# Performance work log

Hardware: AMD Instinct MI355X
Metric: run time of the kernel (lower is better)

## Reference

```python
"""Hybrid decoder layer (DEPTH layers, here 1): parallel head groups (Hymba-style) mixing an
RWKV-7 time-mixing group and a sliding-window GQA group with attention sinks, T5 relative
position bias and QK-norm, followed by a dense SwiGLU FFN. Both sub-layers are pre-RMSNorm
and adaLN-modulated (shift, scale, gate) by a per-sequence conditioning vector c.

Inputs:  x (BATCH, SEQ, D_MODEL) float32, c (BATCH, D_MODEL) float32, plus parameters.
Output:  (BATCH, SEQ, D_MODEL).
"""
import math
import jax, jax.numpy as jnp
from jax import lax

D_MODEL = 1024
BATCH = 4
SEQ = 8192
DEPTH = 1

HEAD_DIM = 64
RWKV_HEADS = 8
RWKV_W = RWKV_HEADS * HEAD_DIM
DECAY_LORA = 64
AAA_LORA = 64
GATE_LORA = 128
RWKV_COLS = 3 * RWKV_W + DECAY_LORA + AAA_LORA + GATE_LORA
RWKV_GN_EPS = 64e-5
N_Q_HEADS = 8
N_KV_HEADS = 2
GQA_GROUP = N_Q_HEADS // N_KV_HEADS
ATT_Q_W = N_Q_HEADS * HEAD_DIM
ATT_KV_W = N_KV_HEADS * HEAD_DIM
ATT_COLS = ATT_Q_W + 2 * ATT_KV_W
WINDOW = 128
ATT_BLOCK = 128
ATT_SCALE = 1.0 / math.sqrt(HEAD_DIM)
NUM_BUCKETS = 32
MAX_DISTANCE = 128
MIX_W = RWKV_W + ATT_Q_W
IN_COLS = RWKV_COLS + ATT_COLS
D_FF = ((8 * D_MODEL // 3 + 255) // 256) * 256
N_MOD = 6
NORM_EPS = 1e-6
NEG_INF = -1e30


def rmsnorm(x, g):
    x = x.astype(jnp.float32)
    return x * lax.rsqrt(jnp.mean(x * x, axis=-1, keepdims=True) + NORM_EPS) * g


def token_shift(t):
    return jnp.pad(t, ((0, 0), (1, 0), (0, 0)))[:, :-1]


def t5_bucket(n):
    max_exact = NUM_BUCKETS // 2
    is_small = n < max_exact
    n_f = jnp.maximum(n, 1).astype(jnp.float32)
    large = max_exact + (jnp.log(n_f / max_exact) / math.log(MAX_DISTANCE / max_exact)
                         * (NUM_BUCKETS - max_exact)).astype(jnp.int32)
    large = jnp.minimum(large, NUM_BUCKETS - 1)
    return jnp.where(is_small, n, large)


def rwkv7_group(p, rwkv_mu, w0, w_lora_up, a0, a_lora_up, g_lora_up, k_k, k_a, r_k, lnx_g, lnx_b):
    B, S, _ = p.shape
    p = p + (token_shift(p) - p) * rwkv_mu
    o = 0
    r = p[..., o:o + RWKV_W]; o += RWKV_W
    k = p[..., o:o + RWKV_W]; o += RWKV_W
    v = p[..., o:o + RWKV_W]; o += RWKV_W
    xw = p[..., o:o + DECAY_LORA]; o += DECAY_LORA
    xa = p[..., o:o + AAA_LORA]; o += AAA_LORA
    xg = p[..., o:o + GATE_LORA]

    w = -jax.nn.softplus(-(w0 + jnp.tanh(xw) @ w_lora_up)) - 0.5
    decay = jnp.exp(-jnp.exp(w))
    a = jax.nn.sigmoid(a0 + xa @ a_lora_up)
    g = jax.nn.sigmoid(xg) @ g_lora_up

    hs = (B, S, RWKV_HEADS, HEAD_DIM)
    kk = (k * k_k).reshape(hs)
    kk = kk / jnp.maximum(jnp.linalg.norm(kk, axis=-1, keepdims=True), 1e-12)
    k = k * (1.0 + (a - 1.0) * k_a)

    r_h, k_h, v_h = r.reshape(hs), k.reshape(hs), v.reshape(hs)
    a_h = a.reshape(hs)
    tm = lambda t: jnp.transpose(t, (1, 0, 2, 3)).astype(jnp.float32)
    xs = (tm(r_h), tm(decay.reshape(hs)), tm(k_h), tm(v_h), tm(-kk), tm(kk * a_h))

    def step(state, inp):
        r_t, w_t, k_t, v_t, a_t, b_t = inp
        sa = jnp.einsum('bhij,bhj->bhi', state, a_t)
        state = (state * w_t[:, :, None, :] + sa[..., None] * b_t[:, :, None, :]
                 + v_t[..., None] * k_t[:, :, None, :])
        return state, jnp.einsum('bhij,bhj->bhi', state, r_t)

    s0 = jnp.zeros((B, RWKV_HEADS, HEAD_DIM, HEAD_DIM), jnp.float32)
    _, y = lax.scan(step, s0, xs)
    y = jnp.transpose(y, (1, 0, 2, 3))

    mu = jnp.mean(y, axis=-1, keepdims=True)
    var = jnp.mean(jnp.square(y - mu), axis=-1, keepdims=True)
    y = ((y - mu) * lax.rsqrt(var + RWKV_GN_EPS)).reshape(B, S, RWKV_W) * lnx_g + lnx_b
    bonus = jnp.sum(r_h * k_h * r_k, axis=-1, keepdims=True) * v_h
    return (y + bonus.reshape(B, S, RWKV_W)) * g


def swa_group(p, q_norm_g, k_norm_g, sinks, rel_bias):
    B, S, _ = p.shape
    nb = S // ATT_BLOCK
    q = p[..., :ATT_Q_W].reshape(B, S, N_KV_HEADS, GQA_GROUP, HEAD_DIM)
    k = p[..., ATT_Q_W:ATT_Q_W + ATT_KV_W].reshape(B, S, N_KV_HEADS, HEAD_DIM)
    v = p[..., ATT_Q_W + ATT_KV_W:].reshape(B, S, N_KV_HEADS, HEAD_DIM)
    q = rmsnorm(q, q_norm_g).reshape(B, nb, ATT_BLOCK, N_KV_HEADS, GQA_GROUP, HEAD_DIM)
    k = rmsnorm(k, k_norm_g)

    def windows(t):
        t = jnp.pad(t, ((0, 0), (ATT_BLOCK, 0), (0, 0), (0, 0)))
        t = t.reshape(B, nb + 1, ATT_BLOCK, N_KV_HEADS, HEAD_DIM)
        return jnp.concatenate([t[:, :-1], t[:, 1:]], axis=2)

    kw, vw = windows(k), windows(v.astype(jnp.float32))
    logits = jnp.einsum('bnqhgd,bnkhd->bnhgqk', q, kw) * ATT_SCALE

    qi = jnp.arange(ATT_BLOCK)[:, None]
    kj = jnp.arange(2 * ATT_BLOCK)[None, :]
    dist = qi + ATT_BLOCK - kj
    bias = rel_bias[t5_bucket(jnp.maximum(dist, 0))]
    bias = jnp.transpose(bias, (2, 0, 1)).reshape(N_KV_HEADS, GQA_GROUP, ATT_BLOCK, 2 * ATT_BLOCK)
    key_pos = jnp.arange(nb)[:, None, None] * ATT_BLOCK - ATT_BLOCK + kj[None]
    valid = ((dist >= 0) & (dist < WINDOW))[None] & (key_pos >= 0)
    logits = jnp.where(valid[None, :, None, None], logits + bias.astype(jnp.float32), NEG_INF)

    sink = jnp.broadcast_to(sinks.reshape(N_KV_HEADS, GQA_GROUP, 1, 1).astype(jnp.float32),
                            logits.shape[:-1] + (1,))
    probs = jax.nn.softmax(jnp.concatenate([logits, sink], axis=-1), axis=-1)[..., :-1]
    out = jnp.einsum('bnhgqk,bnkhd->bnqhgd', probs, vw)
    return out.reshape(B, S, ATT_Q_W)


def setup_inputs(seed: int = 0) -> dict:
    key = jax.random.key(seed)
    ks = jax.random.split(key, 32)
    f = jnp.float32
    nrm = lambda i, shape, s: jax.random.normal(ks[i], shape, f) * s
    return {
        "x": nrm(0, (BATCH, SEQ, D_MODEL), 1.0),
        "c": nrm(1, (BATCH, D_MODEL), 1.0),
        "w_ada": nrm(2, (D_MODEL, N_MOD * D_MODEL), 0.5 * D_MODEL ** -0.5),
        "b_ada": nrm(3, (N_MOD * D_MODEL,), 0.01),
        "norm1_g": 1.0 + nrm(4, (D_MODEL,), 0.02),
        "w_in": nrm(5, (D_MODEL, IN_COLS), D_MODEL ** -0.5),
        "rwkv_mu": jax.random.uniform(ks[6], (RWKV_COLS,), f),
        "w0": nrm(7, (RWKV_W,), 0.5),
        "w_lora_up": nrm(8, (DECAY_LORA, RWKV_W), 0.5 * DECAY_LORA ** -0.5),
        "a0": nrm(9, (RWKV_W,), 0.1),
        "a_lora_up": nrm(10, (AAA_LORA, RWKV_W), 0.5 * AAA_LORA ** -0.5),
        "g_lora_up": nrm(11, (GATE_LORA, RWKV_W), GATE_LORA ** -0.5),
        "k_k": 0.85 + nrm(12, (RWKV_W,), 0.02),
        "k_a": 1.0 + nrm(13, (RWKV_W,), 0.02),
        "r_k": nrm(14, (RWKV_HEADS, HEAD_DIM), 0.1),
        "lnx_g": 1.0 + nrm(15, (RWKV_W,), 0.02),
        "lnx_b": nrm(16, (RWKV_W,), 0.01),
        "q_norm_g": 1.0 + nrm(17, (HEAD_DIM,), 0.02),
        "k_norm_g": 1.0 + nrm(18, (HEAD_DIM,), 0.02),
        "sinks": nrm(19, (N_Q_HEADS,), 0.5),
        "rel_bias": nrm(20, (NUM_BUCKETS, N_Q_HEADS), 0.5),
        "w_out": nrm(21, (MIX_W, D_MODEL), MIX_W ** -0.5),
        "norm2_g": 1.0 + nrm(22, (D_MODEL,), 0.02),
        "w_gate": nrm(23, (D_MODEL, D_FF), D_MODEL ** -0.5),
        "w_up": nrm(24, (D_MODEL, D_FF), D_MODEL ** -0.5),
        "w_down": nrm(25, (D_FF, D_MODEL), D_FF ** -0.5),
    }


def reference(x, c, w_ada, b_ada, norm1_g, w_in, rwkv_mu, w0, w_lora_up, a0, a_lora_up,
              g_lora_up, k_k, k_a, r_k, lnx_g, lnx_b, q_norm_g, k_norm_g, sinks, rel_bias,
              w_out, norm2_g, w_gate, w_up, w_down):
    out_dtype = x.dtype
    h_res = x.astype(jnp.float32)
    mod = jax.nn.silu(c.astype(jnp.float32)) @ w_ada + b_ada
    shift1, scale1, gate1, shift2, scale2, gate2 = [m[:, None, :] for m in jnp.split(mod, N_MOD, axis=-1)]

    for _ in range(DEPTH):
        h = rmsnorm(h_res, norm1_g) * (1.0 + scale1) + shift1
        proj = h @ w_in
        y_rwkv = rwkv7_group(proj[..., :RWKV_COLS], rwkv_mu, w0, w_lora_up, a0, a_lora_up,
                             g_lora_up, k_k, k_a, r_k, lnx_g, lnx_b)
        y_att = swa_group(proj[..., RWKV_COLS:], q_norm_g, k_norm_g, sinks, rel_bias)
        mix = jnp.concatenate([y_rwkv, y_att], axis=-1) @ w_out
        h_res = h_res + gate1 * mix
        h2 = rmsnorm(h_res, norm2_g) * (1.0 + scale2) + shift2
        ffn = (jax.nn.silu(h2 @ w_gate) * (h2 @ w_up)) @ w_down
        h_res = h_res + gate2 * ffn

    return h_res.astype(out_dtype)
```

## Files before the change

### kernel.hip

```cpp
#include <hip/hip_runtime.h>
#include <hip/hip_cooperative_groups.h>
#include <cstdio>
#include <cstdint>
#include <cstring>
namespace pg8 {
#define PG8_LAS __attribute__((address_space(3)))
typedef unsigned short bf16_t;
typedef short bf16x8 __attribute__((ext_vector_type(8)));
typedef float f32x4 __attribute__((ext_vector_type(4)));
typedef unsigned u32x4 __attribute__((ext_vector_type(4)));
constexpr int BM = 256, BK = 64, HALF = 128, HTB = HALF * BK * 2  , STAGE_BYTES = 8 * HTB, NXCD = 8, WGM = 8;

__host__ __device__ __forceinline__ int lds_byte(int r, int c) { const int st = (r >> 4) * 2 + (c >> 5), rr = r & 15, cc = c & 31, ob = rr * 64 + cc * 2; return st * 1024 + (ob ^ (((ob >> 9) & 1) << 5)); }
__host__ __device__ __forceinline__ void stage_rc(int b, int& R, int& C) { const int st = b / 1024, sb = b % 1024, swz = sb ^ (((sb >> 9) & 1) << 5); R = (st >> 1) * 16 + swz / 64; C = (st & 1) * 32 + (swz % 64) / 2; }
__host__ __device__ __forceinline__ int perm32(int rho) { const int n = rho >> 4, i = rho & 15; return 8 * (i >> 2) + 4 * n + (i & 3); }

struct Unit { int pm, pn; };
struct Gemm { const bf16_t* A; const bf16_t* Bt; int M, N, K, pad; size_t bstride; };

struct StaticOrder {
    int nM, nN, nwg, G, c, wgm;
    __host__ __device__ void init(int M, int N, int G_, int c_, int wgm_ = WGM) { nM = M / BM; nN = N / BM; nwg = nM * nN; G = G_; c = c_; wgm = wgm_; }
    __host__ __device__ bool next(int i, Unit& u) const {
        const long L = (long)i * G + c; if (L >= nwg) return false;
        int wgid = (int)L; { const int q = nwg / NXCD, r = nwg % NXCD, xcd = wgid % NXCD, off = wgid / NXCD; wgid = (xcd < r ? xcd * (q + 1) : r * (q + 1) + (xcd - r) * q) + off; }
        const int nig = wgm * nN, gid = wgid / nig, fm = gid * wgm, gsz = (nM - fm) < wgm ? (nM - fm) : wgm;
        u.pm = fm + ((wgid % nig) % gsz); u.pn = (wgid % nig) / gsz; return true;
    }
    __device__ __forceinline__ void a_ready(const Unit&) const {}
    __device__ __forceinline__ void done(const Unit&) const {}
};

__device__ __forceinline__ unsigned cvt_pk_bf16(float lo, float hi) { unsigned r; asm volatile("v_cvt_pk_bf16_f32 %0, %1, %2" : "=v"(r) : "v"(lo), "v"(hi)); return r; }
template <class Epi, class Sched, bool ALIGN_EPI = false, bool SP2 = false>
__device__ __forceinline__ void gemm_phase(PG8_LAS unsigned char* lds, const Gemm g, const Sched& S, const Epi& E, const int wv) {
    int lane__; asm volatile("v_mbcnt_lo_u32_b32 %0, -1, 0\n\tv_mbcnt_hi_u32_b32 %0, -1, %0" : "=v"(lane__)); const int tid_ = wv * 64 + lane__;
    const int tid = tid_, wid = __builtin_amdgcn_readfirstlane(tid >> 6), lane = tid & 63, wr = wid >> 2, wc = wid & 3, fr = lane & 15, fq = lane >> 4;
    const int K = g.K, nt = K / BK;
    unsigned voffA[2], voffB[2];
#pragma unroll
    for (int i = 0; i < 2; ++i) { int R, C; stage_rc(tid * 16 + i * 8192, R, C); const int Rb = Epi::PERM ? ((R & ~31) + perm32(R & 31)) : R;
        voffA[i] = (unsigned)(R * K + C) * 2u; voffB[i] = (unsigned)(Rb * K + C) * 2u; }
    const size_t kstep = (size_t)(BK * 2);
    const size_t hstep = (size_t)HALF * K * 2;
    const size_t tstep = 2 * hstep;
    const unsigned ldsw = (unsigned)wid * 1024u;
    const int aoff = lds_byte(wr * 64 + fr, fq * 8), boff = lds_byte(wc * 32 + fr, fq * 8);
#define PG8_SA(b, h) (((b) * 2 + (h)) * HTB)
#define PG8_SB(b, h) ((4 + (b) * 2 + (h)) * HTB)
#define PG8_STAGE(bufoff, gbase, voff) do { _Pragma("unroll") for (int _i = 0; _i < 2; ++_i) \
        __builtin_amdgcn_global_load_lds((const unsigned*)((const char*)(gbase) + (voff)[_i]), (PG8_LAS unsigned*)(lds + (bufoff) + ldsw + _i * 8192), 16, 0, 0); } while (0)
#define PG8_LDA(dst, b, h) do { _Pragma("unroll") for (int m = 0; m < 4; ++m) _Pragma("unroll") for (int k = 0; k < 2; ++k) dst[m][k] = *(const PG8_LAS bf16x8*)(lds + PG8_SA(b, h) + aoff + m * 2048 + k * 1024); } while (0)
#define PG8_LDB(dst, b, h) do { _Pragma("unroll") for (int n = 0; n < 2; ++n) _Pragma("unroll") for (int k = 0; k < 2; ++k) dst[n][k] = *(const PG8_LAS bf16x8*)(lds + PG8_SB(b, h) + boff + n * 2048 + k * 1024); } while (0)
#define PG8_MMA(ai, bj, At, Bt) do { __builtin_amdgcn_s_setprio(1); _Pragma("unroll") for (int m = 0; m < 4; ++m) _Pragma("unroll") for (int n = 0; n < 2; ++n) _Pragma("unroll") for (int k = 0; k < 2; ++k) \
        acc[ai][bj][m][n] = __builtin_amdgcn_mfma_f32_16x16x32_bf16(Bt[n][k], At[m][k], acc[ai][bj][m][n], 0, 0, 0); __builtin_amdgcn_s_setprio(0); } while (0)
#define PG8_WAIT_V(n) asm volatile("s_waitcnt vmcnt(" #n ")" ::: "memory")
#define PG8_WAIT_L(n) asm volatile("s_waitcnt lgkmcnt(" #n ")" ::: "memory")
#define PG8_BAR __builtin_amdgcn_s_barrier()
#define PG8_SCHED __builtin_amdgcn_sched_barrier(0)
    Unit cur, nxt; int ui = 0;
    if (!S.next(0, cur)) return;
    f32x4 acc[2][2][4][2];
#pragma unroll
    for (int a = 0; a < 2; ++a)
#pragma unroll
        for (int b = 0; b < 2; ++b)
#pragma unroll
            for (int m = 0; m < 4; ++m)
#pragma unroll
                for (int n = 0; n < 2; ++n) acc[a][b][m][n] = (f32x4){0.f, 0.f, 0.f, 0.f};
    bf16x8 At[4][2], B0[2][2], B1[2][2];
    const char* cA = (const char*)g.A + (size_t)cur.pm * tstep; const char* cB = (const char*)g.Bt + (size_t)cur.pn * tstep + (size_t)(cur.pm >> 5) * g.bstride;
    S.a_ready(cur);
    if constexpr (SP2) {
        PG8_STAGE(PG8_SB(0, 0), cB, voffB); PG8_STAGE(PG8_SB(0, 1), cB + hstep, voffB); PG8_STAGE(PG8_SA(0, 0), cA, voffA); PG8_STAGE(PG8_SA(0, 1), cA + hstep, voffA);
        if (wr == 1) PG8_BAR;
        PG8_WAIT_V(2); PG8_BAR;
        PG8_STAGE(PG8_SB(1, 0), cB + kstep, voffB); PG8_STAGE(PG8_SA(1, 0), cA + kstep, voffA); PG8_STAGE(PG8_SB(1, 1), cB + hstep + kstep, voffB);
        PG8_WAIT_V(6); PG8_BAR;
    } else {
        PG8_STAGE(PG8_SB(0, 0), cB, voffB); PG8_STAGE(PG8_SA(0, 0), cA, voffA); PG8_STAGE(PG8_SB(0, 1), cB + hstep, voffB); PG8_STAGE(PG8_SA(0, 1), cA + hstep, voffA);
        if (wr == 1) PG8_BAR;
        PG8_WAIT_V(4); PG8_BAR;
        PG8_STAGE(PG8_SB(1, 0), cB + kstep, voffB); PG8_STAGE(PG8_SA(1, 0), cA + kstep, voffA); PG8_STAGE(PG8_SB(1, 1), cB + hstep + kstep, voffB);
        PG8_WAIT_V(6); PG8_BAR;
    }
    for (;;) {
        const bool has_next = S.next(ui + 1, nxt);
        const char* nA = has_next ? (const char*)g.A + (size_t)nxt.pm * tstep : cA; const char* nB = has_next ? (const char*)g.Bt + (size_t)nxt.pn * tstep + (size_t)(nxt.pm >> 5) * g.bstride : cB;
        for (int t = 0; t < nt; t += 2) {
            const bool last = (t == nt - 2);
            const char* a1 = cA + (size_t)(t + 1) * kstep;
            const char* a2 = last ? nA : cA + (size_t)(t + 2) * kstep; const char* b2 = last ? nB : cB + (size_t)(t + 2) * kstep;
            const char* a3 = a2 + kstep; const char* b3 = b2 + kstep;
            if (last && has_next) S.a_ready(nxt);
            if constexpr (SP2) {
            PG8_LDB(B0, 0, 0); PG8_LDB(B1, 0, 1); PG8_SCHED; PG8_LDA(At, 0, 0); PG8_STAGE(PG8_SA(1, 1), a1 + hstep, voffA);
            PG8_WAIT_V(8); PG8_WAIT_L(0); PG8_BAR; PG8_MMA(0, 0, At, B0); PG8_MMA(0, 1, At, B1); PG8_BAR; PG8_SCHED;
            PG8_LDA(At, 0, 1); PG8_STAGE(PG8_SB(0, 0), b2, voffB); PG8_STAGE(PG8_SB(0, 1), b2 + hstep, voffB); PG8_STAGE(PG8_SA(0, 0), a2, voffA);
            PG8_WAIT_V(8); PG8_WAIT_L(0); PG8_BAR; PG8_MMA(1, 0, At, B0); PG8_MMA(1, 1, At, B1); PG8_BAR; PG8_SCHED;
            PG8_LDB(B0, 1, 0); PG8_LDB(B1, 1, 1); PG8_SCHED; PG8_LDA(At, 1, 0); PG8_STAGE(PG8_SA(0, 1), a2 + hstep, voffA);
            PG8_WAIT_V(8); PG8_WAIT_L(0); PG8_BAR; PG8_MMA(0, 0, At, B0); PG8_MMA(0, 1, At, B1); PG8_BAR; PG8_SCHED;
            PG8_LDA(At, 1, 1); PG8_STAGE(PG8_SB(1, 0), b3, voffB); PG8_STAGE(PG8_SB(1, 1), b3 + hstep, voffB); PG8_STAGE(PG8_SA(1, 0), a3, voffA);
            PG8_WAIT_V(8); PG8_WAIT_L(0); PG8_BAR; PG8_MMA(1, 0, At, B0); PG8_MMA(1, 1, At, B1); PG8_BAR; PG8_SCHED;
            } else {
            PG8_LDB(B0, 0, 0); PG8_SCHED; PG8_LDA(At, 0, 0); PG8_STAGE(PG8_SA(1, 1), a1 + hstep, voffA);
            PG8_WAIT_L(8); PG8_BAR; PG8_WAIT_L(0); PG8_MMA(0, 0, At, B0); PG8_BAR; PG8_SCHED;
            PG8_LDB(B1, 0, 1); PG8_STAGE(PG8_SB(0, 0), b2, voffB);
            PG8_BAR; PG8_WAIT_L(0); PG8_MMA(0, 1, At, B1); PG8_BAR;
            PG8_LDA(At, 0, 1); PG8_STAGE(PG8_SA(0, 0), a2, voffA);
            PG8_BAR; PG8_WAIT_L(0); PG8_MMA(1, 0, At, B0); PG8_BAR; PG8_SCHED;
            PG8_STAGE(PG8_SB(0, 1), b2 + hstep, voffB);
            PG8_WAIT_V(6); PG8_BAR; PG8_MMA(1, 1, At, B1); PG8_BAR;
            PG8_LDB(B0, 1, 0); PG8_SCHED; PG8_LDA(At, 1, 0); PG8_STAGE(PG8_SA(0, 1), a2 + hstep, voffA);
            PG8_WAIT_L(8); PG8_BAR; PG8_WAIT_L(0); PG8_MMA(0, 0, At, B0); PG8_BAR; PG8_SCHED;
            PG8_LDB(B1, 1, 1); PG8_STAGE(PG8_SB(1, 0), b3, voffB);
            PG8_BAR; PG8_WAIT_L(0); PG8_MMA(0, 1, At, B1); PG8_BAR;
            PG8_LDA(At, 1, 1); PG8_STAGE(PG8_SA(1, 0), a3, voffA);
            PG8_BAR; PG8_WAIT_L(0); PG8_MMA(1, 0, At, B0); PG8_BAR; PG8_SCHED;
            PG8_STAGE(PG8_SB(1, 1), b3 + hstep, voffB);
            PG8_WAIT_V(6); PG8_BAR; PG8_MMA(1, 1, At, B1); PG8_BAR;
            }
        }
        if constexpr (ALIGN_EPI) { if (wr == 0) PG8_BAR; }
        if constexpr (!Epi::AFTER_DRAIN) { E(acc, cur, wr, wc, fr, fq); S.done(cur); }
        if (!has_next) break;
#pragma unroll
        for (int a = 0; a < 2; ++a)
#pragma unroll
            for (int b = 0; b < 2; ++b)
#pragma unroll
                for (int m = 0; m < 4; ++m)
#pragma unroll
                    for (int n = 0; n < 2; ++n) acc[a][b][m][n] = (f32x4){0.f, 0.f, 0.f, 0.f};
        cur = nxt; cA = nA; cB = nB; ++ui;
        if constexpr (ALIGN_EPI) { if (wr == 1) PG8_BAR; }
    }
    PG8_WAIT_V(0);
    if constexpr (!ALIGN_EPI) { if (wr == 0) PG8_BAR; }
    PG8_BAR;
    if constexpr (Epi::AFTER_DRAIN) { E.fused(acc, cur, wr, wc, fr, fq, lds, wid, lane); S.done(cur); }
#undef PG8_SA
#undef PG8_SB
#undef PG8_STAGE
#undef PG8_LDA
#undef PG8_LDB
#undef PG8_MMA
#undef PG8_WAIT_V
#undef PG8_WAIT_L
#undef PG8_BAR
#undef PG8_SCHED
}
}

constexpr int BATCH = 4, SEQ = 8192, NTOK = BATCH * SEQ, DM = 1024, INC = 2560, RW = 512, RCOLS = 1792, DFF = 2816, NMOD = 6 * DM;
constexpr float NORM_EPS = 1e-6f, GN_EPS = 64e-5f;
typedef unsigned short bf16;
typedef float f32x4 __attribute__((ext_vector_type(4)));
typedef unsigned u32x4 __attribute__((ext_vector_type(4)));
typedef unsigned u32x2 __attribute__((ext_vector_type(2)));
#define LAS __attribute__((address_space(3)))

typedef float f32x2_t __attribute__((ext_vector_type(2))); typedef __bf16 bf16x2_t __attribute__((ext_vector_type(2)));
__device__ __forceinline__ unsigned pk2(float lo, float hi) { f32x2_t v = {lo, hi}; bf16x2_t b = __builtin_convertvector(v, bf16x2_t); return __builtin_bit_cast(unsigned, b); }
__device__ __forceinline__ unsigned f2bf(float f) { return pk2(f, 0.f) & 0xffffu; }
__device__ __forceinline__ int lane_fresh() { int l; asm volatile("v_mbcnt_lo_u32_b32 %0, -1, 0\n\tv_mbcnt_hi_u32_b32 %0, -1, %0" : "=v"(l)); return l; }
__device__ __forceinline__ float bf2f(bf16 v) { return __builtin_bit_cast(float, (unsigned)v << 16); }
__device__ __forceinline__ float rows_sum(float v) {
    auto a = __builtin_amdgcn_permlane16_swap(__builtin_bit_cast(unsigned, v), __builtin_bit_cast(unsigned, v), false, false);
    v = __builtin_bit_cast(float, a[0]) + __builtin_bit_cast(float, a[1]);
    auto b = __builtin_amdgcn_permlane32_swap(__builtin_bit_cast(unsigned, v), __builtin_bit_cast(unsigned, v), false, false);
    return __builtin_bit_cast(float, b[0]) + __builtin_bit_cast(float, b[1]);
}
__device__ __forceinline__ float wave_sum(float v) {
#pragma unroll
    for (int o = 1; o < 64; o <<= 1) v += __shfl_xor(v, o);
    return v;
}
__device__ __forceinline__ float sigmoidf_(float x) { return 1.0f / (1.0f + expf(-x)); }
__device__ __forceinline__ float siluf_(float x) { return x / (1.0f + expf(-x)); }
__device__ __forceinline__ float softplusf_(float x) { return fmaxf(x, 0.f) + log1pf(expf(-fabsf(x))); }

__constant__ unsigned char T5B[128] = {0, 1, 2, 3, 4, 5, 6, 7, 8, 9, 10, 11, 12, 13, 14, 15, 16, 16, 16, 17, 17, 18, 18, 18, 19, 19, 19, 20, 20, 20, 20, 21, 21, 21, 21, 22, 22, 22, 22, 22, 23, 23, 23, 23, 23, 23, 24, 24, 24, 24, 24, 24, 25, 25, 25, 25, 25, 25, 25, 26, 26, 26, 26, 26, 26, 26, 26, 27, 27, 27, 27, 27, 27, 27, 27, 27, 27, 28, 28, 28, 28, 28, 28, 28, 28, 28, 28, 29, 29, 29, 29, 29, 29, 29, 29, 29, 29, 29, 29, 30, 30, 30, 30, 30, 30, 30, 30, 30, 30, 30, 30, 30, 30, 31, 31, 31, 31, 31, 31, 31, 31, 31, 31, 31, 31, 31, 31, 31};

constexpr size_t MiB = 1u << 20;
constexpr size_t WS_CTL = 0, CTL_ZERO_BYTES = 1 * MiB;
constexpr size_t WS_MOD = 256 * 1024;
constexpr size_t WS_SSQ = 512 * 1024;
constexpr size_t WS_CGU = 640 * 1024;
constexpr size_t WS_WIN = 2 * MiB;
constexpr size_t WS_WOUT = 22 * MiB;
constexpr size_t WS_WGU = 24 * MiB;
constexpr size_t WS_WDN = 68 * MiB;
constexpr size_t WS_C1 = 832 * 1024;
constexpr size_t WS_RSTD1 = 1 * MiB;
constexpr size_t WS_PAR = 768 * 1024;
constexpr int PO_MU = 0, PO_W0 = 1792, PO_A0 = 2304, PO_KK = 2816, PO_KA = 3328, PO_RK = 3840, PO_LG = 4352, PO_LB = 4864, PO_QG = 5376, PO_KG = 5440, PO_SINK = 5504, PO_RB = 5512, PO_N1 = 5768, PO_N2 = 6792;
constexpr size_t WS_LORA = 74 * MiB;
constexpr size_t WS_XB = 76 * MiB;
constexpr size_t WS_PROJ = 140 * MiB;
constexpr size_t WS_YMIX = 300 * MiB;
constexpr size_t WS_H2 = 364 * MiB;
constexpr size_t WS_PRE = 428 * MiB;
constexpr size_t WS_BON = 492 * MiB;
constexpr size_t WS_END = 494 * MiB;
#define XB_TMO      128
#define XB_XCNT(j)  (256  + 64 * (j))
#define XB_XSUB(j)  (1280 + 64 * (j))
#define XB_XGEN(j)  (2304 + 64 * (j))
#define XB_TOP      3328
#define XB_TOPGEN   3392
#define XCD_BAR_WORDS 3456
#define XB_SPIN_CAP (1u << 18)


__device__ __forceinline__ unsigned xb_ld(unsigned* p)              { return __hip_atomic_load(p, __ATOMIC_RELAXED, __HIP_MEMORY_SCOPE_AGENT); }
__device__ __forceinline__ unsigned xb_add(unsigned* p, unsigned v) { return __hip_atomic_fetch_add(p, v, __ATOMIC_RELAXED, __HIP_MEMORY_SCOPE_AGENT); }
__device__ __forceinline__ unsigned xb_xcc_id() { return (unsigned)__builtin_amdgcn_s_getreg((3 << 11) | 20) & 0xFu; }
#define XB_SPIN(cond, bar) do { unsigned _sp = 0; while (cond) { __builtin_amdgcn_s_sleep(1); \
    if ((++_sp & 255u) == 0u) { if (xb_ld(&(bar)[XB_TMO])) break; if (_sp > XB_SPIN_CAP) { atomicAdd(&(bar)[XB_TMO], 1u); break; } } } } while (0)

struct XcdBarrier {
    int wv;
    unsigned* bar; unsigned x;
    volatile LAS unsigned* st;
};

__device__ __forceinline__ XcdBarrier xcd_barrier_post(unsigned* bar, volatile LAS unsigned* st, int wv) {
    XcdBarrier b; b.wv = wv; b.bar = bar; b.x = xb_xcc_id(); b.st = st;
    if (wv == 0 && lane_fresh() == 0) (void)xb_add(&bar[XB_XCNT(b.x)], 1u);
    return b;
}
__device__ __forceinline__ void xcd_barrier_complete(unsigned* bar, unsigned x, unsigned& nloc, unsigned& nx) {
    const unsigned G = gridDim.x * gridDim.y * gridDim.z;
    unsigned sum, cnt, mine, sp = 0u;
    for (;;) {
        sum = 0u; cnt = 0u; mine = 0u;
#pragma unroll
        for (unsigned j = 0; j < 16; ++j) { const unsigned c = xb_ld(&bar[XB_XCNT(j)]); sum += c; cnt += (c > 0u) ? 1u : 0u; mine = (j == x) ? c : mine; }
        if (sum == G) break;
        __builtin_amdgcn_s_sleep(1);
        if ((++sp & 255u) == 0u) { if (xb_ld(&bar[XB_TMO])) break; if (sp > XB_SPIN_CAP) { atomicAdd(&bar[XB_TMO], 1u); break; } }
    }
    nloc = mine > 0u ? mine : 1u; nx = cnt > 0u ? cnt : 1u;
}

__device__ __forceinline__ void xcd_barrier(const XcdBarrier& b) {
    asm volatile("s_waitcnt vmcnt(0)" ::: "memory");
    __syncthreads();
    if (b.wv == 0 && lane_fresh() == 0) {
        unsigned* bar = b.bar;
        __builtin_amdgcn_s_waitcnt(0);
        unsigned nloc = b.st[0], nx = b.st[1];
        if (nloc == 0u) { xcd_barrier_complete(bar, b.x, nloc, nx); b.st[0] = nloc; b.st[1] = nx; }
        const unsigned old = xb_add(&bar[XB_XSUB(b.x)], 1u);
        const unsigned gen = old / nloc;
        if (old + 1u == (gen + 1u) * nloc) {
            __builtin_amdgcn_fence(__ATOMIC_RELEASE, "agent");
            asm volatile("s_waitcnt vmcnt(0)" ::: "memory");
            const unsigned og = xb_add(&bar[XB_TOP], 1u);
            const unsigned tg = og / nx;
            if (og + 1u == (tg + 1u) * nx) xb_add(&bar[XB_TOPGEN], 1u);
            else XB_SPIN(xb_ld(&bar[XB_TOPGEN]) == tg, bar);
            __builtin_amdgcn_fence(__ATOMIC_ACQUIRE, "agent");
            xb_add(&bar[XB_XGEN(b.x)], 1u);
            asm volatile("s_waitcnt vmcnt(0)" ::: "memory");
        } else {
            XB_SPIN(xb_ld(&bar[XB_XGEN(b.x)]) == gen, bar);
            __builtin_amdgcn_fence(__ATOMIC_ACQUIRE, "agent");
            asm volatile("s_waitcnt vmcnt(0)" ::: "memory");
        }
    }
    __syncthreads();
}
using pg8::Unit;
struct EpiStoreBf16 {
    static constexpr bool PERM = true, AFTER_DRAIN = false;
    bf16* O; int ldc; int pad;
    __device__ __forceinline__ void operator()(const f32x4 (&acc)[2][2][4][2], const Unit& u, int wr, int wc, int fr, int fq) const {
        const int row0 = u.pm * 256 + wr * 64 + fr, col0 = u.pn * 256 + wc * 32 + 8 * fq;
#pragma unroll
        for (int ai = 0; ai < 2; ++ai)
#pragma unroll
            for (int m = 0; m < 4; ++m) { bf16* rowp = O + (size_t)(row0 + ai * 128 + m * 16) * ldc + col0;
#pragma unroll
                for (int bj = 0; bj < 2; ++bj) { const f32x4 v0 = acc[ai][bj][m][0], v1 = acc[ai][bj][m][1]; u32x4 w;
                    w.x = pg8::cvt_pk_bf16(v0[0], v0[1]); w.y = pg8::cvt_pk_bf16(v0[2], v0[3]); w.z = pg8::cvt_pk_bf16(v1[0], v1[1]); w.w = pg8::cvt_pk_bf16(v1[2], v1[3]);
                    *(u32x4*)(rowp + bj * 128) = w; } }
    }
};
struct EpiResid {
    static constexpr bool PERM = false, AFTER_DRAIN = false;
    const float* base; float* out; const float* gate;
    __device__ __forceinline__ void operator()(const f32x4 (&acc)[2][2][4][2], const Unit& u, int wr, int wc, int fr, int fq) const {
        const int b = u.pm >> 5, col0 = u.pn * 256 + wc * 32 + 4 * fq;
#pragma unroll
        for (int bj = 0; bj < 2; ++bj)
#pragma unroll
            for (int n = 0; n < 2; ++n) { const f32x4 gv = *(const f32x4*)(gate + b * NMOD + col0 + bj * 128 + n * 16);
#pragma unroll
                for (int ai = 0; ai < 2; ++ai)
#pragma unroll
                    for (int m = 0; m < 4; ++m) { const size_t off = (size_t)(u.pm * 256 + ai * 128 + wr * 64 + m * 16 + fr) * DM + col0 + bj * 128 + n * 16;
                        const f32x4 bs = *(const f32x4*)(base + off); *(f32x4*)(out + off) = bs + gv * acc[ai][bj][m][n]; } }
    }
};
struct EpiSwiglu {
    static constexpr bool PERM = true, AFTER_DRAIN = false;
    bf16* act;
    __device__ __forceinline__ void operator()(const f32x4 (&acc)[2][2][4][2], const Unit& u, int wr, int wc, int fr, int fq) const {
        const int row0 = u.pm * 256 + wr * 64 + fr, col0 = u.pn * 128 + wc * 32 + 8 * fq;
#pragma unroll
        for (int ai = 0; ai < 2; ++ai)
#pragma unroll
            for (int m = 0; m < 4; ++m) { const f32x4 g0 = acc[ai][0][m][0], g1 = acc[ai][0][m][1], u0 = acc[ai][1][m][0], u1 = acc[ai][1][m][1]; float r[8];
#pragma unroll
                for (int e = 0; e < 4; ++e) { r[e] = g0[e] * __builtin_amdgcn_rcpf(1.0f + __builtin_amdgcn_exp2f(-1.4426950408889634f * g0[e])) * u0[e]; r[4 + e] = g1[e] * __builtin_amdgcn_rcpf(1.0f + __builtin_amdgcn_exp2f(-1.4426950408889634f * g1[e])) * u1[e]; }
                u32x4 w; w.x = pg8::cvt_pk_bf16(r[0], r[1]); w.y = pg8::cvt_pk_bf16(r[2], r[3]); w.z = pg8::cvt_pk_bf16(r[4], r[5]); w.w = pg8::cvt_pk_bf16(r[6], r[7]);
                *(u32x4*)(act + (size_t)(row0 + ai * 128 + m * 16) * DFF + col0) = w; }
    }
};


struct EpiResidNorm {
    static constexpr bool PERM = false, AFTER_DRAIN = false;
    const float* base; float* out; const float* gate; bf16* hb; float* ssq;
    __device__ __forceinline__ void operator()(const f32x4 (&acc)[2][2][4][2], const Unit& u, int wr, int wc, int fr, int fq) const {
        const int b = u.pm >> 5, col0 = u.pn * 256 + wc * 32 + 4 * fq;
        f32x4 gv[2][2];
#pragma unroll
        for (int bj = 0; bj < 2; ++bj)
#pragma unroll
            for (int n = 0; n < 2; ++n) gv[bj][n] = *(const f32x4*)(gate + b * NMOD + col0 + bj * 128 + n * 16);
#pragma unroll
        for (int ai = 0; ai < 2; ++ai)
#pragma unroll
            for (int m = 0; m < 4; ++m) {
                const int row = u.pm * 256 + ai * 128 + wr * 64 + m * 16 + fr; float sq = 0.f;
#pragma unroll
                for (int bj = 0; bj < 2; ++bj)
#pragma unroll
                    for (int n = 0; n < 2; ++n) { const size_t off = (size_t)row * DM + col0 + bj * 128 + n * 16;
                        const f32x4 hv = *(const f32x4*)(base + off) + gv[bj][n] * acc[ai][bj][m][n];
                        *(f32x4*)(out + off) = hv;
                        u32x2 w; w.x = pg8::cvt_pk_bf16(hv[0], hv[1]); w.y = pg8::cvt_pk_bf16(hv[2], hv[3]); *(u32x2*)(hb + off) = w;
                        sq += (hv[0] * hv[0] + hv[1] * hv[1]) + (hv[2] * hv[2] + hv[3] * hv[3]); }
                sq += __shfl_xor(sq, 16); sq += __shfl_xor(sq, 32);
                if (fq == 0) atomicAdd(ssq + row, sq);
            }
    }
};
struct EpiSwigluNorm {
    static constexpr bool PERM = true, AFTER_DRAIN = false;
    bf16* act; const float* ssq; const float* cgu;
    __device__ __forceinline__ void operator()(const f32x4 (&acc)[2][2][4][2], const Unit& u, int wr, int wc, int fr, int fq) const {
        const int row0 = u.pm * 256 + wr * 64 + fr, col0 = u.pn * 128 + wc * 32 + 8 * fq, b = u.pm >> 5;
        const float* cg = cgu + (size_t)b * (2 * DFF) + u.pn * 256 + wc * 32 + 8 * fq;
        const f32x4 cg0 = *(const f32x4*)(cg), cg1 = *(const f32x4*)(cg + 4), cu0 = *(const f32x4*)(cg + 128), cu1 = *(const f32x4*)(cg + 132);
#pragma unroll
        for (int ai = 0; ai < 2; ++ai)
#pragma unroll
            for (int m = 0; m < 4; ++m) { const int row = row0 + ai * 128 + m * 16;
                const float rstd = 1.0f / sqrtf(ssq[row] * (1.f / DM) + NORM_EPS);
                const f32x4 g0 = acc[ai][0][m][0] * rstd + cg0, g1 = acc[ai][0][m][1] * rstd + cg1, u0 = acc[ai][1][m][0] * rstd + cu0, u1 = acc[ai][1][m][1] * rstd + cu1; float r[8];
#pragma unroll
                for (int e = 0; e < 4; ++e) { r[e] = g0[e] * __builtin_amdgcn_rcpf(1.0f + __builtin_amdgcn_exp2f(-1.4426950408889634f * g0[e])) * u0[e]; r[4 + e] = g1[e] * __builtin_amdgcn_rcpf(1.0f + __builtin_amdgcn_exp2f(-1.4426950408889634f * g1[e])) * u1[e]; }
                u32x4 w; w.x = pg8::cvt_pk_bf16(r[0], r[1]); w.y = pg8::cvt_pk_bf16(r[2], r[3]); w.z = pg8::cvt_pk_bf16(r[4], r[5]); w.w = pg8::cvt_pk_bf16(r[6], r[7]);
                __builtin_nontemporal_store(w, (u32x4*)(act + (size_t)row * DFF + col0)); }
    }
};

struct EpiResidNormB {
    static constexpr bool PERM = true, AFTER_DRAIN = false;
    const bf16* base; const float* gate; bf16* hb; float* ssq;
    __device__ __forceinline__ void operator()(const f32x4 (&acc)[2][2][4][2], const Unit& u, int wr, int wc, int fr, int fq) const {
        const int b = u.pm >> 5, col0 = u.pn * 256 + wc * 32 + 8 * fq;
        f32x4 gv[2][2];
#pragma unroll
        for (int bj = 0; bj < 2; ++bj)
#pragma unroll
            for (int n = 0; n < 2; ++n) gv[bj][n] = *(const f32x4*)(gate + b * NMOD + col0 + bj * 128 + n * 4);
#pragma unroll
        for (int ai = 0; ai < 2; ++ai)
#pragma unroll
            for (int m = 0; m < 4; ++m) {
                const int row = u.pm * 256 + ai * 128 + wr * 64 + m * 16 + fr; float sq = 0.f;
#pragma unroll
                for (int bj = 0; bj < 2; ++bj) { const size_t off = (size_t)row * DM + col0 + bj * 128;
                    const u32x4 xv = __builtin_nontemporal_load((const u32x4*)(base + off));
                    f32x4 x0, x1; x0[0] = __builtin_bit_cast(float, xv.x << 16); x0[1] = __builtin_bit_cast(float, xv.x & 0xffff0000u); x0[2] = __builtin_bit_cast(float, xv.y << 16); x0[3] = __builtin_bit_cast(float, xv.y & 0xffff0000u);
                    x1[0] = __builtin_bit_cast(float, xv.z << 16); x1[1] = __builtin_bit_cast(float, xv.z & 0xffff0000u); x1[2] = __builtin_bit_cast(float, xv.w << 16); x1[3] = __builtin_bit_cast(float, xv.w & 0xffff0000u);
                    const f32x4 h0 = x0 + gv[bj][0] * acc[ai][bj][m][0], h1 = x1 + gv[bj][1] * acc[ai][bj][m][1];
                    u32x4 w; w.x = pg8::cvt_pk_bf16(h0[0], h0[1]); w.y = pg8::cvt_pk_bf16(h0[2], h0[3]); w.z = pg8::cvt_pk_bf16(h1[0], h1[1]); w.w = pg8::cvt_pk_bf16(h1[2], h1[3]);
                    *(u32x4*)(hb + off) = w;
                    sq += ((h0[0] * h0[0] + h0[1] * h0[1]) + (h0[2] * h0[2] + h0[3] * h0[3])) + ((h1[0] * h1[0] + h1[1] * h1[1]) + (h1[2] * h1[2] + h1[3] * h1[3])); }
                sq += __shfl_xor(sq, 16); sq += __shfl_xor(sq, 32);
                if (fq == 0) atomicAdd(ssq + row, sq);
            }
    }
};
struct EpiFinalB {
    static constexpr bool PERM = true, AFTER_DRAIN = false;
    const bf16* hb; float* out; const float* gate;
    __device__ __forceinline__ void operator()(const f32x4 (&acc)[2][2][4][2], const Unit& u, int wr, int wc, int fr, int fq) const {
        const int b = u.pm >> 5, col0 = u.pn * 256 + wc * 32 + 8 * fq;
        f32x4 gv[2][2];
#pragma unroll
        for (int bj = 0; bj < 2; ++bj)
#pragma unroll
            for (int n = 0; n < 2; ++n) gv[bj][n] = *(const f32x4*)(gate + b * NMOD + col0 + bj * 128 + n * 4);
#pragma unroll
        for (int ai = 0; ai < 2; ++ai)
#pragma unroll
            for (int m = 0; m < 4; ++m) {
                const int row = u.pm * 256 + ai * 128 + wr * 64 + m * 16 + fr;
#pragma unroll
                for (int bj = 0; bj < 2; ++bj) { const size_t off = (size_t)row * DM + col0 + bj * 128;
                    const u32x4 hv = __builtin_nontemporal_load((const u32x4*)(hb + off));
                    f32x4 o0, o1;
                    o0[0] = __builtin_bit_cast(float, hv.x << 16); o0[1] = __builtin_bit_cast(float, hv.x & 0xffff0000u); o0[2] = __builtin_bit_cast(float, hv.y << 16); o0[3] = __builtin_bit_cast(float, hv.y & 0xffff0000u);
                    o1[0] = __builtin_bit_cast(float, hv.z << 16); o1[1] = __builtin_bit_cast(float, hv.z & 0xffff0000u); o1[2] = __builtin_bit_cast(float, hv.w << 16); o1[3] = __builtin_bit_cast(float, hv.w & 0xffff0000u);
                    __builtin_nontemporal_store(o0 + gv[bj][0] * acc[ai][bj][m][0], (f32x4*)(out + off)); __builtin_nontemporal_store(o1 + gv[bj][1] * acc[ai][bj][m][1], (f32x4*)(out + off + 4)); }
            }
    }
};

struct EpiStoreBf16Norm {
    static constexpr bool PERM = true, AFTER_DRAIN = false;
    bf16* O; const float* rstd; const float* cvec; int ldc; int pad;
    __device__ __forceinline__ void operator()(const f32x4 (&acc)[2][2][4][2], const Unit& u, int wr, int wc, int fr, int fq) const {
        const int row0 = u.pm * 256 + wr * 64 + fr, col0 = u.pn * 256 + wc * 32 + 8 * fq, b = u.pm >> 5;
        f32x4 cv[2][2];
#pragma unroll
        for (int bj = 0; bj < 2; ++bj)
#pragma unroll
            for (int n = 0; n < 2; ++n) cv[bj][n] = *(const f32x4*)(cvec + (size_t)b * ldc + col0 + bj * 128 + n * 4);
#pragma unroll
        for (int ai = 0; ai < 2; ++ai)
#pragma unroll
            for (int m = 0; m < 4; ++m) { const int row = row0 + ai * 128 + m * 16; const float rs = rstd[row]; bf16* rowp = O + (size_t)row * ldc + col0;
#pragma unroll
                for (int bj = 0; bj < 2; ++bj) { const f32x4 v0 = acc[ai][bj][m][0] * rs + cv[bj][0], v1 = acc[ai][bj][m][1] * rs + cv[bj][1]; u32x4 w;
                    w.x = pg8::cvt_pk_bf16(v0[0], v0[1]); w.y = pg8::cvt_pk_bf16(v0[2], v0[3]); w.z = pg8::cvt_pk_bf16(v1[0], v1[1]); w.w = pg8::cvt_pk_bf16(v1[2], v1[3]);
                    __builtin_nontemporal_store(w, (u32x4*)(rowp + bj * 128)); } }
    }
};

namespace cg = cooperative_groups;
struct Params {
    const float *x, *c, *w_ada, *b_ada, *norm1_g, *w_in, *rwkv_mu, *w0, *w_lora_up, *a0, *a_lora_up, *g_lora_up, *k_k, *k_a, *r_k, *lnx_g, *lnx_b,
                *q_norm_g, *k_norm_g, *sinks, *rel_bias, *w_out, *norm2_g, *w_gate, *w_up, *w_down;
    float* out; unsigned char* ws;
};
#define LDS_WAIT() asm volatile("s_waitcnt lgkmcnt(0)" ::: "memory")

__device__ __forceinline__ void p_mod(const Params& P, float* mod, float* lds, const int wv) {
    float (*sc)[64] = (float (*)[64])lds;
    const int tid = wv * 64 + lane_fresh();
    for (int it = blockIdx.x; it < 12 * 16; it += gridDim.x) {
        const int nb = it % 12, kc = it / 12;
        __syncthreads();
        if (tid < 256) { const int b = tid >> 6, k = tid & 63; sc[b][k] = siluf_(P.c[b * DM + kc * 64 + k]); }
        __syncthreads();
        const int n = nb * 512 + tid;
        float a0 = 0.f, a1 = 0.f, a2 = 0.f, a3 = 0.f;
#pragma unroll 8
        for (int k = 0; k < 64; ++k) { const float w = P.w_ada[(size_t)(kc * 64 + k) * NMOD + n]; a0 += sc[0][k] * w; a1 += sc[1][k] * w; a2 += sc[2][k] * w; a3 += sc[3][k] * w; }
        if (kc == 0) { const float bb = P.b_ada[n]; a0 += bb; a1 += bb; a2 += bb; a3 += bb; }
        atomicAdd(mod + 0 * NMOD + n, a0); atomicAdd(mod + 1 * NMOD + n, a1); atomicAdd(mod + 2 * NMOD + n, a2); atomicAdd(mod + 3 * NMOD + n, a3);
    }
}

__device__ __forceinline__ int rowmap(int n, int mode) { return mode == 0 ? n : ((n >> 7) * 256 + (mode == 2 ? 128 : 0) + (n & 127)); }
__device__ __forceinline__ void transpose_item(const float* W, int K, int N, bf16* WT, int mode, float* scr, int item, int lane) {
    const int nblk = N / 32, kb = item / nblk, nb = item % nblk, k0 = 64 * kb, n0 = 32 * nb;
#pragma unroll 8
    for (int i = 0; i < 32; ++i) { const int kk = 2 * i + (lane >> 5); scr[kk * 33 + (lane & 31)] = W[(size_t)(k0 + kk) * N + n0 + (lane & 31)]; }
    LDS_WAIT();
    const int c = lane & 7;
#pragma unroll
    for (int j = 0; j < 4; ++j) { const int n = (lane >> 3) + 8 * j; const float* s = scr + (8 * c) * 33 + n;
        u32x4 o; o.x = pk2(s[0 * 33], s[1 * 33]); o.y = pk2(s[2 * 33], s[3 * 33]); o.z = pk2(s[4 * 33], s[5 * 33]); o.w = pk2(s[6 * 33], s[7 * 33]);
        *(u32x4*)(WT + (size_t)rowmap(n0 + n, mode) * K + k0 + 8 * c) = o; }
    LDS_WAIT();
}
__device__ __forceinline__ void p_transposes(const Params& P, bf16* Win_t, bf16* Wout_t, bf16* Wgu_t, bf16* Wdn_t, bf16* WLT, bf16* ALT, bf16* GLT, float* lds, const int wv) {
    const int wave = wv, lane = lane_fresh();
    float* scr = lds + 1024 + wave * (64 * 33);
    constexpr int I_IN = (DM / 64) * (INC / 32), I_OUT = (DM / 64) * (DM / 32), I_G = (DM / 64) * (DFF / 32), I_DN = (DFF / 64) * (DM / 32);
    constexpr int I_L = (64 / 64) * (RW / 32), I_GL = (128 / 64) * (RW / 32);
    constexpr int NIT = I_OUT + I_DN + 2 * I_L + I_GL;
    for (int it = blockIdx.x * 8 + wave; it < NIT; it += gridDim.x * 8) {
        int r = it;
        if (r < I_OUT) { transpose_item(P.w_out, DM, DM, Wout_t, 0, scr, r, lane); continue; } r -= I_OUT;
        if (r < I_DN) { transpose_item(P.w_down, DFF, DM, Wdn_t, 0, scr, r, lane); continue; } r -= I_DN;
        if (r < I_L) { transpose_item(P.w_lora_up, 64, RW, WLT, 0, scr, r, lane); continue; } r -= I_L;
        if (r < I_L) { transpose_item(P.a_lora_up, 64, RW, ALT, 0, scr, r, lane); continue; } r -= I_L;
        transpose_item(P.g_lora_up, 128, RW, GLT, 0, scr, r, lane);
    }
}

__device__ __forceinline__ void p_modnorm(const float* src, const float* g, const float* mod, int shift_off, int scale_off, bf16* dst, const int wv) {
    const int wave = wv, lane = lane_fresh();
    for (int row = blockIdx.x * 8 + wave; row < NTOK; row += gridDim.x * 8) {
        const int b = row >> 13;
        const f32x4* xr = (const f32x4*)(src + (size_t)row * DM) + lane;
        f32x4 v[4]; float s = 0.f;
#pragma unroll
        for (int j = 0; j < 4; ++j) { v[j] = xr[64 * j]; s += (v[j].x * v[j].x + v[j].y * v[j].y) + (v[j].z * v[j].z + v[j].w * v[j].w); }
        const float rstd = 1.0f / sqrtf(wave_sum(s) * (1.f / DM) + NORM_EPS);
        unsigned long long* o8 = (unsigned long long*)(dst + (size_t)row * DM) + lane;
#pragma unroll
        for (int j = 0; j < 4; ++j) {
            const int col = 4 * lane + 256 * j;
            const f32x4 gg = *(const f32x4*)(g + col), sc = *(const f32x4*)(mod + b * NMOD + scale_off + col), sh = *(const f32x4*)(mod + b * NMOD + shift_off + col);
            const f32x4 o = v[j] * rstd * gg * (sc + 1.0f) + sh;
            o8[64 * j] = (unsigned long long)pk2(o.x, o.y) | ((unsigned long long)pk2(o.z, o.w) << 32);
        }
    }
}


__device__ __forceinline__ void fold_item(const float* W, int N, int NT, const float* g, const float* mod, int shift_off, int scale_off, bf16* WT, float* cvec, int mode, float* scr, int item, int lane) {
    constexpr int K = DM;
    const int nblk = N / 32, kb = item / nblk, nb = item % nblk, k0 = 64 * kb, n0 = 32 * nb;
#pragma unroll 8
    for (int i = 0; i < 32; ++i) { const int kk = 2 * i + (lane >> 5); scr[kk * 33 + (lane & 31)] = W[(size_t)(k0 + kk) * N + n0 + (lane & 31)]; }
    LDS_WAIT();
    const int c = lane & 7;
#pragma unroll 1
    for (int b = 0; b < 4; ++b) {
        const float* sc = mod + b * NMOD + scale_off + k0 + 8 * c;
        float G[8];
#pragma unroll
        for (int q = 0; q < 8; ++q) G[q] = g[k0 + 8 * c + q] * (1.0f + sc[q]);
#pragma unroll
        for (int j = 0; j < 4; ++j) { const int n = (lane >> 3) + 8 * j; const float* s = scr + (8 * c) * 33 + n;
            u32x4 o; o.x = pk2(s[0 * 33] * G[0], s[1 * 33] * G[1]); o.y = pk2(s[2 * 33] * G[2], s[3 * 33] * G[3]); o.z = pk2(s[4 * 33] * G[4], s[5 * 33] * G[5]); o.w = pk2(s[6 * 33] * G[6], s[7 * 33] * G[7]);
            *(u32x4*)(WT + (size_t)b * NT * K + (size_t)rowmap(n0 + n, mode) * K + k0 + 8 * c) = o; }
        const float* sh = mod + b * NMOD + shift_off + k0 + (lane >> 5) * 32;
        float a = 0.f;
#pragma unroll 8
        for (int q = 0; q < 32; ++q) a += sh[q] * scr[((lane >> 5) * 32 + q) * 33 + (lane & 31)];
        a += __shfl_xor(a, 32);
        if (lane < 32) atomicAdd(cvec + (size_t)b * NT + rowmap(n0 + lane, mode), a);
    }
    LDS_WAIT();
}
__device__ __forceinline__ void p_fold(const float* w_in, const float* w_gate, const float* w_up, const float* g1, const float* g2, const float* mod, bf16* Win_b, float* c1, bf16* Wgu_b, float* cgu, float* lds, const int wv) {
    const int wave = wv, lane = lane_fresh();
    float* scr = lds + 1024 + wave * (64 * 33);
    constexpr int I_G = (DM / 64) * (DFF / 32), I_IN = (DM / 64) * (INC / 32);
    for (int it = blockIdx.x * 8 + wave; it < 2 * I_G + I_IN; it += gridDim.x * 8) {
        if (it < I_G) fold_item(w_gate, DFF, 2 * DFF, g2, mod, 3 * DM, 4 * DM, Wgu_b, cgu, 1, scr, it, lane);
        else if (it < 2 * I_G) fold_item(w_up, DFF, 2 * DFF, g2, mod, 3 * DM, 4 * DM, Wgu_b, cgu, 2, scr, it - I_G, lane);
        else fold_item(w_in, INC, INC, g1, mod, 0, DM, Win_b, c1, 0, scr, it - 2 * I_G, lane);
    }
}
__device__ __forceinline__ void p_xb(const float* x, bf16* xb, float* rstd1, const int wv) {
    const int wave = wv, lane = lane_fresh();
    for (int row = blockIdx.x * 8 + wave; row < NTOK; row += gridDim.x * 8) {
        const f32x4* xr = (const f32x4*)(x + (size_t)row * DM) + lane;
        f32x4 v[4]; float s = 0.f;
#pragma unroll
        for (int j = 0; j < 4; ++j) { v[j] = __builtin_nontemporal_load(xr + 64 * j); s += (v[j].x * v[j].x + v[j].y * v[j].y) + (v[j].z * v[j].z + v[j].w * v[j].w); }
        s = wave_sum(s);
        if (lane == 0) rstd1[row] = 1.0f / sqrtf(s * (1.f / DM) + NORM_EPS);
        unsigned long long* o8 = (unsigned long long*)(xb + (size_t)row * DM) + lane;
#pragma unroll
        for (int j = 0; j < 4; ++j) o8[64 * j] = (unsigned long long)pk2(v[j].x, v[j].y) | ((unsigned long long)pk2(v[j].z, v[j].w) << 32);
    }
}

typedef short bf16x8 __attribute__((ext_vector_type(8)));
constexpr int LDA_ = 72;
constexpr int ARR = 64 * LDA_ * 2;
constexpr int O_NAT_A = 0, O_NAT_R = ARR, O_NAT_B = 2 * ARR, O_NAT_K = 3 * ARR, O_TR_A = 4 * ARR, O_TR_BH = 5 * ARR, O_TR_KH = 6 * ARR, O_TR_V = 7 * ARR;
constexpr int AABF_LD = 68;
constexpr int O_AABF = 8 * ARR, O_WT = O_AABF;
constexpr int O_AAK = O_AABF + 64 * AABF_LD * 4, O_U0T = O_NAT_K;
constexpr int O_ARB = O_AAK + ARR, O_ARK = O_ARB + ARR, O_TM = O_ARK + ARR, O_PT = O_TM + ARR;
constexpr int O_WSUM = O_PT + ARR, O_EGC = O_WSUM + 2048, O_RN = O_EGC + 256, O_PARX = O_RN + 256  , O_PAR = O_PARX + 512  , O_CHUNK_END = O_PAR + 8 * 2048;
static_assert(O_CHUNK_END <= 163840 - 1024, "chunk LDS map");

__device__ __forceinline__ f32x4 mm_tile(const LAS unsigned char* X, const LAS unsigned char* Y, int xa, int yb, int fr, int fq, f32x4 acc) {
#pragma unroll
    for (int ks = 0; ks < 2; ++ks) {
        const bf16x8 xf = *(const LAS bf16x8*)(X + ((xa + fr) * LDA_ + ks * 32 + fq * 8) * 2);
        const bf16x8 yf = *(const LAS bf16x8*)(Y + ((yb + fr) * LDA_ + ks * 32 + fq * 8) * 2);
        acc = __builtin_amdgcn_mfma_f32_16x16x32_bf16(xf, yf, acc, 0, 0, 0);
    }
    return acc;
}
__device__ __forceinline__ void st_tile_bf16(LAS unsigned char* Z, int xa, int yb, int fr, int fq, f32x4 acc) {
    u32x2 w; w.x = pk2(acc[0], acc[1]); w.y = pk2(acc[2], acc[3]);
    *(LAS u32x2*)(Z + ((yb + fr) * LDA_ + xa + 4 * fq) * 2) = w;
}
__device__ __forceinline__ float fexp(float x) { return __builtin_amdgcn_exp2f(x * 1.4426950408889634f); }
__device__ __forceinline__ float fsigmoid(float x) { return __builtin_amdgcn_rcpf(1.0f + fexp(-x)); }
__device__ __forceinline__ float ftanh(float x) { return 1.0f - 2.0f * __builtin_amdgcn_rcpf(1.0f + fexp(2.0f * x)); }
__device__ __forceinline__ float fsoftplus(float x) { return fmaxf(x, 0.f) + 0.6931471805599453f * __builtin_amdgcn_logf(1.0f + fexp(-fabsf(x))); }
template <int CTRL> __device__ __forceinline__ float dpp_mov(float v) { return __builtin_bit_cast(float, __builtin_amdgcn_update_dpp(0, __builtin_bit_cast(int, v), CTRL, 0xf, 0xf, true)); }
__device__ __forceinline__ float sum8(float v) { v += dpp_mov<0xB1>(v); v += dpp_mov<0x4E>(v); v += dpp_mov<0x141>(v); return v; }
__device__ __forceinline__ float bflo(unsigned u) { return __builtin_bit_cast(float, u << 16); }
__device__ __forceinline__ float bfhi(unsigned u) { return __builtin_bit_cast(float, u & 0xffff0000u); }
struct ChunkBufs { unsigned char *DG, *YI, *MQ, *H0; float* BON; const bf16 *WLT, *ALT, *GLT, *PRE; };

__device__ __forceinline__ void p_pre(const Params& P, const bf16* proj, bf16* PRE, const int wv) {
    const int lane = lane_fresh(), c0 = (lane & 31) * 8;
    const f32x4 m0 = *(const f32x4*)(P.rwkv_mu + 1536 + c0), m1 = *(const f32x4*)(P.rwkv_mu + 1536 + c0 + 4);
    for (int rp = blockIdx.x * 8 + wv; rp < NTOK / 2; rp += gridDim.x * 8) {
        const int row = rp * 2 + (lane >> 5);
        const bool first = (row & (SEQ - 1)) == 0;
        const u32x4 cu = *(const u32x4*)(proj + (size_t)row * INC + 1536 + c0);
        const u32x4 prv = *(const u32x4*)(proj + (size_t)(first ? row : row - 1) * INC + 1536 + c0);
        float v[8];
#pragma unroll
        for (int e = 0; e < 4; ++e) { const float c_lo = bflo(cu[e]), c_hi = bfhi(cu[e]), p_lo = first ? 0.f : bflo(prv[e]), p_hi = first ? 0.f : bfhi(prv[e]);
            const float mlo = (e < 2) ? m0[2 * e] : m1[2 * e - 4], mhi = (e < 2) ? m0[2 * e + 1] : m1[2 * e - 3];
            v[2 * e] = c_lo + (p_lo - c_lo) * mlo; v[2 * e + 1] = c_hi + (p_hi - c_hi) * mhi; }
        if (c0 < 64) {
#pragma unroll
            for (int e = 0; e < 8; ++e) v[e] = ftanh(v[e]); }
        else if (c0 >= 128) {
#pragma unroll
            for (int e = 0; e < 8; ++e) v[e] = fsigmoid(v[e]); }
        u32x4 o; o.x = pk2(v[0], v[1]); o.y = pk2(v[2], v[3]); o.z = pk2(v[4], v[5]); o.w = pk2(v[6], v[7]);
        *(u32x4*)(PRE + (size_t)row * 256 + c0) = o;
    }
}
struct RawLd { u32x4 xw, xa, k_c, k_p, r_c, r_p, v_c, v_p; bf16x8 wf0, wf1; };
__device__ __forceinline__ void chunk_issue(RawLd& R, const bf16* proj, const ChunkBufs& CB, int unit, int tid) {
    const int ch = unit & 127, h = (unit >> 7) & 7, b = unit >> 10, t = tid >> 3, kc = (tid & 7) * 8;
    const size_t row = (size_t)b * SEQ + ch * 64 + t, prow = (ch == 0 && t == 0) ? row : row - 1;
    const bf16* pc = proj + row * INC; const bf16* pp = proj + prow * INC;
    R.xw = *(const u32x4*)(CB.PRE + row * 256 + kc); R.xa = *(const u32x4*)(CB.PRE + row * 256 + 64 + kc);
    R.k_c = *(const u32x4*)(pc + 512 + h * 64 + kc); R.k_p = *(const u32x4*)(pp + 512 + h * 64 + kc);
    R.r_c = *(const u32x4*)(pc + h * 64 + kc); R.r_p = *(const u32x4*)(pp + h * 64 + kc); R.v_c = *(const u32x4*)(pc + 1024 + h * 64 + kc); R.v_p = *(const u32x4*)(pp + 1024 + h * 64 + kc);
    { const int wave = tid >> 6, lane = tid & 63; const bf16* Wt = ((wave >> 2) ? CB.ALT : CB.WLT) + (size_t)(h * 64 + (wave & 3) * 16 + (lane & 15)) * 64 + (lane >> 4) * 8; R.wf0 = *(const bf16x8*)(Wt); R.wf1 = *(const bf16x8*)(Wt + 32); }
}
__device__ __forceinline__ void p_chunkA(const Params& P, const bf16* proj, const ChunkBufs& CB, unsigned char* lds_, const int wv) {
    LAS unsigned char* L = (LAS unsigned char*)lds_;
    const int tid_ = wv * 64 + lane_fresh();
    const int tid = tid_, wave = wv, lane = tid & 63, fr = lane & 15, fq = lane >> 4;
    LAS float* wsum = (LAS float*)(L + O_WSUM);
    LAS float* egc = (LAS float*)(L + O_EGC);
    constexpr int O_XW = O_ARK, O_XA = O_TM, O_ZW = O_AABF, O_ZA = O_AAK, ZLD = 68, O_PB = O_ARK;
    constexpr int O_AABH = O_PT, O_TMT = O_NAT_A, O_ZT1 = O_NAT_B, O_ZT2 = O_NAT_K;
    constexpr int RLD = 72, O_RAWR = O_NAT_A, O_RAWK = O_RAWR + 65 * RLD * 2, O_RAWV = O_RAWK + 65 * RLD * 2;
    static_assert(O_RAWV + 65 * RLD * 2 <= O_TR_A, "raw staging fits the natural arrays");
    RawLd cur, nxt;
    {
        LAS float* par = (LAS float*)(L + O_PAR); const int c = tid_;
        par[0 * 512 + c] = P.rwkv_mu[c]; par[1 * 512 + c] = P.rwkv_mu[512 + c]; par[2 * 512 + c] = P.rwkv_mu[1024 + c]; par[3 * 512 + c] = P.r_k[c];
        par[4 * 512 + c] = P.w0[c]; par[5 * 512 + c] = P.a0[c]; par[6 * 512 + c] = P.k_k[c]; par[7 * 512 + c] = P.k_a[c];
    }
    if ((int)blockIdx.x < BATCH * 8 * 128) chunk_issue(cur, proj, CB, blockIdx.x, tid);
    for (int unit = blockIdx.x; unit < BATCH * 8 * 128; unit += gridDim.x) {
        const int ch = unit & 127, h = (unit >> 7) & 7, b = unit >> 10;
        const size_t rowbase = (size_t)b * SEQ + ch * 64;
        const int tidl_ = wv * 64 + lane_fresh();
        const int tid = tidl_, lane = tid & 63, fr = lane & 15, fq = lane >> 4;
        unsigned char* const uDG = CB.DG + (size_t)unit * 8192; unsigned char* const uYI = CB.YI + (size_t)unit * 8192; unsigned char* const uMQ = CB.MQ + (size_t)unit * 16384;
        __syncthreads();
        {
            const int t = tid >> 3, kc = (tid & 7) * 8;
            const bool first = (ch == 0 && t == 0);
            const u32x4 zero4 = (u32x4){0u, 0u, 0u, 0u};
            const u32x4 k_p = first ? zero4 : cur.k_p, r_p = first ? zero4 : cur.r_p, v_p = first ? zero4 : cur.v_p;
            *(LAS u32x4*)(L + O_XW + (t * LDA_ + kc) * 2) = cur.xw; *(LAS u32x4*)(L + O_XA + (t * LDA_ + kc) * 2) = cur.xa;
            {
                const int c0 = 512 + h * 64 + kc;
                const f32x4 m0 = *(const LAS f32x4*)(L + O_PAR + (1 * 512 + h * 64 + kc) * 4), m1 = *(const LAS f32x4*)(L + O_PAR + (1 * 512 + h * 64 + kc + 4) * 4), q0 = *(const LAS f32x4*)(L + O_PAR + (6 * 512 + h * 64 + kc) * 4), q1 = *(const LAS f32x4*)(L + O_PAR + (6 * 512 + h * 64 + kc + 4) * 4);
                float ss = 0.f;
#pragma unroll
                for (int e = 0; e < 4; ++e) { const float c_lo = bflo(cur.k_c[e]), c_hi = bfhi(cur.k_c[e]), p_lo = bflo(k_p[e]), p_hi = bfhi(k_p[e]);
                    const float mlo = (e < 2) ? m0[2 * e] : m1[2 * e - 4], mhi = (e < 2) ? m0[2 * e + 1] : m1[2 * e - 3], klo = (e < 2) ? q0[2 * e] : q1[2 * e - 4], khi = (e < 2) ? q0[2 * e + 1] : q1[2 * e - 3];
                    const float a = (c_lo + (p_lo - c_lo) * mlo) * klo, bq = (c_hi + (p_hi - c_hi) * mhi) * khi; ss += a * a + bq * bq; }
                ss = sum8(ss);
                if ((tid & 7) == 0) *(LAS float*)(L + O_RN + t * 4) = 1.0f / fmaxf(sqrtf(ss), 1e-12f);
            }
            *(LAS u32x4*)(L + O_RAWR + ((t + 1) * RLD + kc) * 2) = cur.r_c; *(LAS u32x4*)(L + O_RAWK + ((t + 1) * RLD + kc) * 2) = cur.k_c; *(LAS u32x4*)(L + O_RAWV + ((t + 1) * RLD + kc) * 2) = cur.v_c;
            if (t == 0) { *(LAS u32x4*)(L + O_RAWR + kc * 2) = r_p; *(LAS u32x4*)(L + O_RAWK + kc * 2) = k_p; *(LAS u32x4*)(L + O_RAWV + kc * 2) = v_p; }
        }
        const int j = lane, tg = wave, col = h * 64 + j;
        const size_t row0 = rowbase + tg * 8;
        __syncthreads();
        {
            const int which = wave >> 2, ct = wave & 3;
            const bf16x8 wf0 = cur.wf0, wf1 = cur.wf1;
            const LAS unsigned char* X = L + (which ? O_XA : O_XW);
#pragma unroll
            for (int tt = 0; tt < 4; ++tt) {
                f32x4 acc = (f32x4){0.f, 0.f, 0.f, 0.f};
                const bf16x8 x0 = *(const LAS bf16x8*)(X + ((tt * 16 + fr) * LDA_ + fq * 8) * 2), x1 = *(const LAS bf16x8*)(X + ((tt * 16 + fr) * LDA_ + 32 + fq * 8) * 2);
                acc = __builtin_amdgcn_mfma_f32_16x16x32_bf16(x0, wf0, acc, 0, 0, 0);
                acc = __builtin_amdgcn_mfma_f32_16x16x32_bf16(x1, wf1, acc, 0, 0, 0);
                *(LAS f32x4*)(L + (which ? O_ZA : O_ZW) + ((ct * 16 + fr) * ZLD + tt * 16 + 4 * fq) * 4) = acc;
            }
        }
        __syncthreads();
        if (unit + (int)gridDim.x < BATCH * 8 * 128) chunk_issue(nxt, proj, CB, unit + gridDim.x, tid);
        {
            float lw[8], kp[8], kk[8], bb[8], r[8], v[8];
            float pr_[9], pk_[9], pv_[9];
#pragma unroll
            for (int q = 0; q < 9; ++q) { pr_[q] = bf2f(*(const LAS unsigned short*)(L + O_RAWR + ((tg * 8 + q) * RLD + j) * 2)); pk_[q] = bf2f(*(const LAS unsigned short*)(L + O_RAWK + ((tg * 8 + q) * RLD + j) * 2)); pv_[q] = bf2f(*(const LAS unsigned short*)(L + O_RAWV + ((tg * 8 + q) * RLD + j) * 2)); }
            const LAS float* par = (const LAS float*)(L + O_PAR) + col;
            const float mur = par[0], muk = par[512], muv = par[1024], rk = par[1536], w0 = par[2048], a0 = par[2560], kkc = par[3072], kac = par[3584];
            const float nw0 = -1.4426950408889634f * w0, na0 = -1.4426950408889634f * a0, kc1 = 1.0f - kac;
            const f32x4 rn0 = *(const LAS f32x4*)(L + O_RN + (tg * 8) * 4), rn1 = *(const LAS f32x4*)(L + O_RN + (tg * 8 + 4) * 4);
            const f32x4 zw0 = *(const LAS f32x4*)(L + O_ZW + (j * ZLD + tg * 8) * 4), zw1 = *(const LAS f32x4*)(L + O_ZW + (j * ZLD + tg * 8 + 4) * 4);
            const f32x4 za0 = *(const LAS f32x4*)(L + O_ZA + (j * ZLD + tg * 8) * 4), za1 = *(const LAS f32x4*)(L + O_ZA + (j * ZLD + tg * 8 + 4) * 4);
#pragma unroll
            for (int tt = 0; tt < 8; ++tt) {
                const float zw = (tt < 4) ? zw0[tt & 3] : zw1[tt & 3], za = (tt < 4) ? za0[tt & 3] : za1[tt & 3];
                r[tt] = pr_[tt + 1] + (pr_[tt] - pr_[tt + 1]) * mur; v[tt] = pv_[tt + 1] + (pv_[tt] - pv_[tt + 1]) * muv;
                const float k = pk_[tt + 1] + (pk_[tt] - pk_[tt + 1]) * muk;
                lw[tt] = -0.8750387749145276f * __builtin_amdgcn_rcpf(1.0f + __builtin_amdgcn_exp2f(__builtin_fmaf(zw, -1.4426950408889634f, nw0)));
                const float a = __builtin_amdgcn_rcpf(1.0f + __builtin_amdgcn_exp2f(__builtin_fmaf(za, -1.4426950408889634f, na0)));
                kk[tt] = k * kkc * ((tt < 4) ? rn0[tt & 3] : rn1[tt & 3]);
                kp[tt] = k * __builtin_fmaf(a, kac, kc1);
                bb[tt] = kk[tt] * a;
                *(LAS float*)(L + O_PB + ((tg * 8 + tt) * ZLD + j) * 4) = r[tt] * kp[tt] * rk;
            }
            float gl[8]; float s = 0.f;
#pragma unroll
            for (int tt = 0; tt < 8; ++tt) { s += lw[tt]; gl[tt] = s; }
            wsum[tg * 64 + j] = s;
            __syncthreads();
            { const int t = tid >> 3, kc = (tid & 7) * 8;
              const f32x4 b0 = *(const LAS f32x4*)(L + O_PB + (t * ZLD + kc) * 4), b1 = *(const LAS f32x4*)(L + O_PB + (t * ZLD + kc + 4) * 4);
              const float bs = sum8(((b0[0] + b0[1]) + (b0[2] + b0[3])) + ((b1[0] + b1[1]) + (b1[2] + b1[3])));
              if ((tid & 7) == 0) CB.BON[(rowbase + t) * 8 + h] = bs; }
            float off = 0.f, tot = 0.f;
#pragma unroll
            for (int g = 0; g < 8; ++g) { const float ws = wsum[g * 64 + j]; tot += ws; if (g < tg) off += ws; }
            const float etot = __builtin_amdgcn_exp2f(tot);
            if (tg == 0) egc[j] = etot;
            u32x4 tA, tBH, tKH, tV;
            float e_prev = __builtin_amdgcn_exp2f(off);
#pragma unroll
            for (int tp = 0; tp < 4; ++tp) {
                float At[2], Rt[2], Bt[2], Kt[2], Bh[2], Kh[2];
#pragma unroll
                for (int u = 0; u < 2; ++u) { const int tt = 2 * tp + u;
                    const float e_i = __builtin_amdgcn_exp2f(off + gl[tt]), e_n = __builtin_amdgcn_rcpf(e_i);
                    At[u] = -kk[tt] * e_prev; Rt[u] = r[tt] * e_i; Bt[u] = bb[tt] * e_n; Kt[u] = kp[tt] * e_n; Bh[u] = Bt[u] * etot; Kh[u] = Kt[u] * etot; e_prev = e_i; }
                const unsigned pa = pk2(At[0], At[1]), pr = pk2(Rt[0], Rt[1]), pb = pk2(Bt[0], Bt[1]), pk_ = pk2(Kt[0], Kt[1]);
                const int t0 = tg * 8 + 2 * tp;
                *(LAS unsigned short*)(L + O_NAT_A + (t0 * LDA_ + j) * 2) = (unsigned short)pa; *(LAS unsigned short*)(L + O_NAT_A + ((t0 + 1) * LDA_ + j) * 2) = (unsigned short)(pa >> 16);
                *(LAS unsigned short*)(L + O_NAT_R + (t0 * LDA_ + j) * 2) = (unsigned short)pr; *(LAS unsigned short*)(L + O_NAT_R + ((t0 + 1) * LDA_ + j) * 2) = (unsigned short)(pr >> 16);
                *(LAS unsigned short*)(L + O_NAT_B + (t0 * LDA_ + j) * 2) = (unsigned short)pb; *(LAS unsigned short*)(L + O_NAT_B + ((t0 + 1) * LDA_ + j) * 2) = (unsigned short)(pb >> 16);
                *(LAS unsigned short*)(L + O_NAT_K + (t0 * LDA_ + j) * 2) = (unsigned short)pk_; *(LAS unsigned short*)(L + O_NAT_K + ((t0 + 1) * LDA_ + j) * 2) = (unsigned short)(pk_ >> 16);
                tA[tp] = pa; tBH[tp] = pk2(Bh[0], Bh[1]); tKH[tp] = pk2(Kh[0], Kh[1]); tV[tp] = pk2(v[2 * tp], v[2 * tp + 1]);
            }
            *(LAS u32x4*)(L + O_TR_A + (j * LDA_ + tg * 8) * 2) = tA;
            *(LAS u32x4*)(L + O_TR_BH + (j * LDA_ + tg * 8) * 2) = tBH;
            *(LAS u32x4*)(L + O_TR_KH + (j * LDA_ + tg * 8) * 2) = tKH;
            *(LAS u32x4*)(L + O_TR_V + (j * LDA_ + tg * 8) * 2) = tV;
        }
        __syncthreads();
#define FRAG(arr, row, ks) (*(const LAS bf16x8*)(lbase + (unsigned)((arr) + (row) * (LDA_ * 2) + (ks) * 64)))
        unsigned lbase = (unsigned)(uintptr_t)L + (unsigned)((fr * LDA_ + fq * 8) * 2); asm volatile("" : "+v"(lbase));
#define MM2(x0, x1, y0, y1, c) __builtin_amdgcn_mfma_f32_16x16x32_bf16(x1, y1, __builtin_amdgcn_mfma_f32_16x16x32_bf16(x0, y0, c, 0, 0, 0), 0, 0, 0)
        const f32x4 zacc = (f32x4){0.f, 0.f, 0.f, 0.f};
        if (wave == 0) {
            {
                bf16x8 xb_[4][2], ya_[4][2];
#pragma unroll
                for (int I = 0; I < 4; ++I)
#pragma unroll
                    for (int ks = 0; ks < 2; ++ks) { xb_[I][ks] = FRAG(O_NAT_B, I * 16, ks); ya_[I][ks] = FRAG(O_NAT_A, I * 16, ks); }
#pragma unroll
                for (int I = 0; I < 4; ++I) { f32x4 d_ = MM2(xb_[I][0], xb_[I][1], ya_[I][0], ya_[I][1], zacc);
#pragma unroll
                    for (int r = 0; r < 4; ++r) d_[r] = (4 * fq + r < fr) ? d_[r] : 0.f;
                    *(LAS f32x4*)(L + O_AABF + ((I * 16 + fr) * AABF_LD + I * 16 + 4 * fq) * 4) = d_; }
            }
            LDS_WAIT();
            const int blk = lane >> 4, c = lane & 15;
            const LAS float* A = (const LAS float*)(L + O_AABF) + (16 * blk) * AABF_LD + 16 * blk;
            f32x4 ar[16][4];
#pragma unroll
            for (int r = 1; r < 16; ++r)
#pragma unroll
                for (int k = 0; k < 4; ++k) if (4 * k < r) ar[r][k] = *(const LAS f32x4*)(A + r * AABF_LD + 4 * k);
            float x[16];
            x[0] = (c == 0) ? 1.f : 0.f;
#pragma unroll
            for (int r = 1; r < 16; ++r) {
                float a0 = (r == c) ? 1.f : 0.f, a1 = 0.f;
#pragma unroll
                for (int q = 0; q < r; ++q) { if (q & 1) a1 += ar[r][q >> 2][q & 3] * x[q]; else a0 += ar[r][q >> 2][q & 3] * x[q]; }
                x[r] = a0 + a1;
            }
#pragma unroll
            for (int r = 0; r < 16; r += 2) { const unsigned pr = pk2(x[r], x[r + 1]);
                *(LAS unsigned short*)(L + O_TM + ((16 * blk + r) * LDA_ + 16 * blk + c) * 2) = (unsigned short)(pr & 0xffffu); *(LAS unsigned short*)(L + O_TM + ((16 * blk + r + 1) * LDA_ + 16 * blk + c) * 2) = (unsigned short)(pr >> 16); }
        } else if (wave != 4) {
            const int v_ = (wave < 4) ? wave - 1 : wave - 2, p = 1 + (v_ >> 1), o = v_ & 1;
            const int oX = (p & 1) ? O_NAT_K : O_NAT_B, oY = (p >> 1) ? O_NAT_R : O_NAT_A;
            const int tA = o, tB = 3 - o, s1 = o ? 1 : 3;
            bf16x8 xf[4][2], yf[2][2];
#pragma unroll
            for (int ks = 0; ks < 2; ++ks) { xf[0][ks] = FRAG(oX, 0, ks); xf[1][ks] = FRAG(oX, 16, ks); xf[2][ks] = FRAG(oX, 32, ks); xf[3][ks] = FRAG(oX, s1 * 16, ks); yf[0][ks] = FRAG(oY, tA * 16, ks); yf[1][ks] = FRAG(oY, tB * 16, ks); }
            f32x4 acc[5]; int tts[5], sts[5];
            acc[0] = MM2(xf[0][0], xf[0][1], yf[0][0], yf[0][1], zacc); tts[0] = tA; sts[0] = 0;
            acc[1] = o ? MM2(xf[3][0], xf[3][1], yf[0][0], yf[0][1], zacc) : MM2(xf[3][0], xf[3][1], yf[1][0], yf[1][1], zacc); tts[1] = o ? tA : tB; sts[1] = s1;
            acc[2] = MM2(xf[0][0], xf[0][1], yf[1][0], yf[1][1], zacc); tts[2] = tB; sts[2] = 0;
            acc[3] = MM2(xf[1][0], xf[1][1], yf[1][0], yf[1][1], zacc); tts[3] = tB; sts[3] = 1;
            acc[4] = MM2(xf[2][0], xf[2][1], yf[1][0], yf[1][1], zacc); tts[4] = tB; sts[4] = 2;
            const int oZ = (p == 1) ? O_AAK : ((p == 2) ? O_ARB : O_ARK);
#pragma unroll
            for (int k = 0; k < 5; ++k) {
                const int t = tts[k] * 16 + fr, s0 = sts[k] * 16 + 4 * fq;
#pragma unroll
                for (int r = 0; r < 4; ++r) { const bool keep = (p < 2) ? (s0 + r < t) : (s0 + r <= t); acc[k][r] = keep ? acc[k][r] : 0.f; }
                st_tile_bf16(L + oZ, sts[k] * 16, tts[k] * 16, fr, fq, acc[k]);
            }
            st_tile_bf16(L + oZ, (o ? 2 : 1) * 16, (o ? 1 : 0) * 16, fr, fq, zacc); st_tile_bf16(L + oZ, (o ? 3 : 2) * 16, (o ? 1 : 0) * 16, fr, fq, zacc); st_tile_bf16(L + oZ, 3 * 16, (o ? 2 : 0) * 16, fr, fq, zacc);
        } else {
            bf16x8 xf[3][2], yf[3][2];
#pragma unroll
            for (int ks = 0; ks < 2; ++ks)
#pragma unroll
                for (int q = 0; q < 3; ++q) { xf[q][ks] = FRAG(O_NAT_B, q * 16, ks); yf[q][ks] = FRAG(O_NAT_A, (q + 1) * 16, ks); }
            f32x4 acc[6];
            acc[0] = MM2(xf[0][0], xf[0][1], yf[0][0], yf[0][1], zacc);
            acc[1] = MM2(xf[0][0], xf[0][1], yf[1][0], yf[1][1], zacc); acc[2] = MM2(xf[1][0], xf[1][1], yf[1][0], yf[1][1], zacc);
            acc[3] = MM2(xf[0][0], xf[0][1], yf[2][0], yf[2][1], zacc); acc[4] = MM2(xf[1][0], xf[1][1], yf[2][0], yf[2][1], zacc); acc[5] = MM2(xf[2][0], xf[2][1], yf[2][0], yf[2][1], zacc);
            st_tile_bf16(L + O_AABH, 0, 16, fr, fq, acc[0]);
            st_tile_bf16(L + O_AABH, 0, 32, fr, fq, acc[1]); st_tile_bf16(L + O_AABH, 16, 32, fr, fq, acc[2]);
            st_tile_bf16(L + O_AABH, 0, 48, fr, fq, acc[3]); st_tile_bf16(L + O_AABH, 16, 48, fr, fq, acc[4]); st_tile_bf16(L + O_AABH, 32, 48, fr, fq, acc[5]);
        }
        __syncthreads();
        asm volatile("" : "+v"(lbase));
        {
            const int isU = wave >> 2, ct = wave & 3;
            const int oXo = isU ? O_U0T : O_WT;
            u32x2 tii[4], ab[6]; f32x4 R_[4];
#pragma unroll
            for (int I = 0; I < 4; ++I) tii[I] = *(const LAS u32x2*)(L + O_TM + ((16 * I + fr) * LDA_ + 16 * I + 4 * fq) * 2);
            if (isU) {
                bf16x8 vf[2], af[4][2];
#pragma unroll
                for (int ks = 0; ks < 2; ++ks) { vf[ks] = FRAG(O_TR_V, ct * 16, ks);
#pragma unroll
                    for (int I = 0; I < 4; ++I) af[I][ks] = FRAG(O_AAK, I * 16, ks); }
#pragma unroll
                for (int I = 0; I < 4; ++I) R_[I] = MM2(af[I][0], af[I][1], vf[0], vf[1], zacc);
            } else {
#pragma unroll
                for (int I = 0; I < 4; ++I) { const u32x2 q_ = *(const LAS u32x2*)(L + O_TR_A + ((16 * ct + fr) * LDA_ + 16 * I + 4 * fq) * 2); R_[I] = (f32x4){bflo(q_.x), bfhi(q_.x), bflo(q_.y), bfhi(q_.y)}; }
            }
#define AB_(I, J) (*(const LAS u32x2*)(L + O_AABH + ((16 * (I) + fr) * LDA_ + 16 * (J) + 4 * fq) * 2))
            ab[0] = AB_(1, 0); ab[1] = AB_(2, 0); ab[2] = AB_(2, 1); ab[3] = AB_(3, 0); ab[4] = AB_(3, 1); ab[5] = AB_(3, 2);
#undef AB_
            const u32x2 z2 = (u32x2){0u, 0u};
#define MK8(lo, hi) __builtin_bit_cast(bf16x8, (u32x4){(lo).x, (lo).y, (hi).x, (hi).y})
#define UNP(q) (f32x4){bflo((q).x), bfhi((q).x), bflo((q).y), bfhi((q).y)}
#define PKA(a_) (u32x2){pk2((a_)[0], (a_)[1]), pk2((a_)[2], (a_)[3])}
            f32x4 X0, X1, X2, X3, a_;
            a_ = R_[0];
            { const u32x2 p = PKA(a_); X0 = __builtin_amdgcn_mfma_f32_16x16x32_bf16(MK8(tii[0], z2), MK8(p, z2), zacc, 0, 0, 0); }
            const u32x2 x0p = PKA(X0);
            a_ = __builtin_amdgcn_mfma_f32_16x16x32_bf16(MK8(ab[0], z2), MK8(x0p, z2), R_[1], 0, 0, 0);
            { const u32x2 p = PKA(a_); X1 = __builtin_amdgcn_mfma_f32_16x16x32_bf16(MK8(tii[1], z2), MK8(p, z2), zacc, 0, 0, 0); }
            const u32x2 x1p = PKA(X1);
            a_ = __builtin_amdgcn_mfma_f32_16x16x32_bf16(MK8(ab[1], ab[2]), MK8(x0p, x1p), R_[2], 0, 0, 0);
            { const u32x2 p = PKA(a_); X2 = __builtin_amdgcn_mfma_f32_16x16x32_bf16(MK8(tii[2], z2), MK8(p, z2), zacc, 0, 0, 0); }
            const u32x2 x2p = PKA(X2);
            a_ = __builtin_amdgcn_mfma_f32_16x16x32_bf16(MK8(ab[3], ab[4]), MK8(x0p, x1p), R_[3], 0, 0, 0);
            a_ = __builtin_amdgcn_mfma_f32_16x16x32_bf16(MK8(ab[5], z2), MK8(x2p, z2), a_, 0, 0, 0);
            { const u32x2 p = PKA(a_); X3 = __builtin_amdgcn_mfma_f32_16x16x32_bf16(MK8(tii[3], z2), MK8(p, z2), zacc, 0, 0, 0); }
#undef MK8
#undef UNP
#undef PKA
            st_tile_bf16(L + oXo, 0, 16 * ct, fr, fq, X0); st_tile_bf16(L + oXo, 16, 16 * ct, fr, fq, X1); st_tile_bf16(L + oXo, 32, 16 * ct, fr, fq, X2); st_tile_bf16(L + oXo, 48, 16 * ct, fr, fq, X3);
        }
        __syncthreads();
        asm volatile("" : "+v"(lbase));
        {
            const int xt = wave & 3, y0 = wave >> 2;
            bf16x8 wtf[2], bhf[2][2], arf[2][2];
#pragma unroll
            for (int ks = 0; ks < 2; ++ks) { wtf[ks] = FRAG(O_WT, xt * 16, ks);
#pragma unroll
                for (int q = 0; q < 2; ++q) { bhf[q][ks] = FRAG(O_TR_BH, (y0 + 2 * q) * 16, ks); arf[q][ks] = FRAG(O_ARB, (y0 + 2 * q) * 16, ks); } }
            u32x2 rr[2];
#pragma unroll
            for (int q = 0; q < 2; ++q) rr[q] = *(const LAS u32x2*)(L + O_NAT_R + (((y0 + 2 * q) * 16 + fr) * LDA_ + xt * 16 + 4 * fq) * 2);
            float eg[2];
#pragma unroll
            for (int q = 0; q < 2; ++q) eg[q] = egc[(y0 + 2 * q) * 16 + fr];
            f32x4 am[2], aq[2];
#pragma unroll
            for (int q = 0; q < 2; ++q) { am[q] = MM2(wtf[0], wtf[1], bhf[q][0], bhf[q][1], zacc); aq[q] = MM2(wtf[0], wtf[1], arf[q][0], arf[q][1], zacc); }
#pragma unroll
            for (int q = 0; q < 2; ++q) {
                const int yt = y0 + 2 * q, yi = yt * 16 + fr, k0 = xt * 16 + 4 * fq, pos = (32 * (xt >> 1) + 8 * fq + 4 * (xt & 1)) * 2;
#pragma unroll
                for (int r = 0; r < 4; ++r) if (k0 + r == yi) am[q][r] += eg[q];
                u32x2 w; w.x = pk2(am[q][0], am[q][1]); w.y = pk2(am[q][2], am[q][3]);
                *(u32x2*)(uMQ + yi * 128 + pos) = w;
                aq[q][0] += bflo(rr[q].x); aq[q][1] += bfhi(rr[q].x); aq[q][2] += bflo(rr[q].y); aq[q][3] += bfhi(rr[q].y);
                u32x2 v; v.x = pk2(aq[q][0], aq[q][1]); v.y = pk2(aq[q][2], aq[q][3]);
                *(u32x2*)(uMQ + 8192 + yi * 128 + pos) = v;
            }
        }
        asm volatile("" : "+v"(lbase));
        {
            const int xt = wave & 3, y0 = wave >> 2;
            bf16x8 bhx[2], khx[2], u0x[2], vx[2], u0y[2][2], vy[2][2], ary[2][2], aky[2][2];
#pragma unroll
            for (int ks = 0; ks < 2; ++ks) { bhx[ks] = FRAG(O_TR_BH, xt * 16, ks); khx[ks] = FRAG(O_TR_KH, xt * 16, ks); u0x[ks] = FRAG(O_U0T, xt * 16, ks); vx[ks] = FRAG(O_TR_V, xt * 16, ks);
#pragma unroll
                for (int q = 0; q < 2; ++q) { u0y[q][ks] = FRAG(O_U0T, (y0 + 2 * q) * 16, ks); vy[q][ks] = FRAG(O_TR_V, (y0 + 2 * q) * 16, ks); ary[q][ks] = FRAG(O_ARB, (y0 + 2 * q) * 16, ks); aky[q][ks] = FRAG(O_ARK, (y0 + 2 * q) * 16, ks); } }
            f32x4 ad[2], ay[2];
#pragma unroll
            for (int q = 0; q < 2; ++q) { ad[q] = MM2(khx[0], khx[1], vy[q][0], vy[q][1], MM2(bhx[0], bhx[1], u0y[q][0], u0y[q][1], zacc)); ay[q] = MM2(vx[0], vx[1], aky[q][0], aky[q][1], MM2(u0x[0], u0x[1], ary[q][0], ary[q][1], zacc)); }
#pragma unroll
            for (int q = 0; q < 2; ++q) { const int yt = y0 + 2 * q;
                u32x2 wd; wd.x = pk2(ad[q][0], ad[q][1]); wd.y = pk2(ad[q][2], ad[q][3]); *(u32x2*)(uDG + (yt * 4 + xt) * 512 + lane * 8) = wd;
                u32x2 wy; wy.x = pk2(ay[q][0], ay[q][1]); wy.y = pk2(ay[q][2], ay[q][3]); *(u32x2*)(uYI + (yt * 4 + xt) * 512 + lane * 8) = wy; }
        }
#undef FRAG
#undef MM2
        cur = nxt;
    }
}

constexpr int SB_NL = 2, SB_Q = 6, SB_DEPTH = 14, SB_SLOT = 10240, SB_FLAGS = SB_DEPTH * SB_SLOT;
static_assert((SB_Q - 1) * SB_NL < SB_DEPTH && SB_Q * 10 <= 63 && SB_DEPTH % SB_NL == 0 && SB_FLAGS + 128 <= 163840, "ring geometry");
__device__ __forceinline__ void glds16(const void* gsrc, unsigned lds_dst) { unsigned keep;
    asm volatile("s_mov_b32 %0, m0\n\ts_mov_b32 m0, %2\n\ts_nop 0\n\tglobal_load_lds_dwordx4 %1, off\n\ts_mov_b32 m0, %0" : "=&s"(keep) : "v"(gsrc), "s"(lds_dst) : "memory"); }
__device__ __forceinline__ void sb_issue(const unsigned char* uMQ, const unsigned char* uDG, int it, int lane, unsigned slot_addr) {
    const int fr = lane & 15, fq = lane >> 4;
#pragma unroll
    for (int jt = 0; jt < 4; ++jt)
#pragma unroll
        for (int ks = 0; ks < 2; ++ks)
            glds16(uMQ + (jt * 16 + fr) * 128 + (32 * ks + 8 * fq) * 2, (unsigned)__builtin_amdgcn_readfirstlane((int)(slot_addr + (jt * 2 + ks) * 1024)));
#pragma unroll
    for (int p = 0; p < 2; ++p)
        glds16(uDG + it * 2048 + p * 1024 + lane * 16, (unsigned)__builtin_amdgcn_readfirstlane((int)(slot_addr + 8192 + p * 1024)));
}
__device__ __forceinline__ unsigned lds_poll(const LAS unsigned* p) { return (unsigned)__builtin_amdgcn_readfirstlane((int)*(const volatile LAS unsigned*)p); }
template <int N> __device__ __forceinline__ void wait_vm() { asm volatile("s_waitcnt vmcnt(%0)" :: "n"(N) : "memory"); }
__device__ __forceinline__ void p_chunkB(const ChunkBufs& CB, unsigned char* lds_, const int wv) {
    LAS unsigned char* L = (LAS unsigned char*)lds_;
    LAS unsigned* flg = (LAS unsigned*)(L + SB_FLAGS);
    for (int item = blockIdx.x; item < 128; item += gridDim.x) {
    __syncthreads();
    if (wv == 0) { const int l0 = lane_fresh(); if (l0 < 32) flg[l0] = 0u; }
    __syncthreads();
    if (wv > SB_NL) continue;
    const int lane = lane_fresh();
    const int pr = (item & 7) + 8 * ((item >> 5) & 3), it = (item >> 3) & 3, h = pr & 7, b = pr >> 3;
    const unsigned lds0 = (unsigned)(uintptr_t)L;
    const size_t u0 = (size_t)(b * 8 + h) * 128;
    if (wv == 0) {
        f32x4 acc[4];
#pragma unroll
        for (int jt = 0; jt < 4; ++jt) acc[jt] = (f32x4){0.f, 0.f, 0.f, 0.f};
        u32x4 mfA[4][2], mfB[4][2]; u32x2 dA[4], dB[4];
#define SB_READ(MF, D, SL) { const LAS unsigned char* S_ = L + (SL) * SB_SLOT; _Pragma("unroll") for (int jt = 0; jt < 4; ++jt) { MF[jt][0] = *(const LAS u32x4*)(S_ + (jt * 2 + 0) * 1024 + lane * 16); MF[jt][1] = *(const LAS u32x4*)(S_ + (jt * 2 + 1) * 1024 + lane * 16); D[jt] = *(const LAS u32x2*)(S_ + 8192 + jt * 512 + lane * 8); } }
        while (lds_poll(flg) != 1u) { }
        asm volatile("" ::: "memory");
        SB_READ(mfA, dA, 0);
        unsigned f = *(const volatile LAS unsigned*)(flg + 1);
        asm volatile("s_waitcnt lgkmcnt(0)" ::: "memory");
        if (lane == 0) flg[16] = 1u;
        int nslot = 1;
        unsigned char* hp = CB.H0 + u0 * 8192 + it * 1024 + lane * 16;
#define SB_STEP(CH, MF, D, MFN, DN) { \
            f32x4 d_[4], a_[4]; \
            _Pragma("unroll") for (int jt = 0; jt < 4; ++jt) { d_[jt][0] = bflo(D[jt].x); d_[jt][1] = bfhi(D[jt].x); d_[jt][2] = bflo(D[jt].y); d_[jt][3] = bfhi(D[jt].y); } \
            u32x4 hb0, hb1; hb0.x = pk2(acc[0][0], acc[0][1]); hb0.y = pk2(acc[0][2], acc[0][3]); hb0.z = pk2(acc[1][0], acc[1][1]); hb0.w = pk2(acc[1][2], acc[1][3]); \
            _Pragma("unroll") for (int jt = 0; jt < 4; ++jt) a_[jt] = __builtin_amdgcn_mfma_f32_16x16x32_bf16(__builtin_bit_cast(bf16x8, MF[jt][0]), __builtin_bit_cast(bf16x8, hb0), d_[jt], 0, 0, 0); \
            __builtin_amdgcn_sched_barrier(0); \
            hb1.x = pk2(acc[2][0], acc[2][1]); hb1.y = pk2(acc[2][2], acc[2][3]); hb1.z = pk2(acc[3][0], acc[3][1]); hb1.w = pk2(acc[3][2], acc[3][3]); \
            __builtin_amdgcn_sched_barrier(0); \
            *(u32x4*)hp = hb0; *(u32x4*)(hp + 4096) = hb1; hp += 8192; \
            if ((CH) + 1 < 128) { \
                unsigned fu = (unsigned)__builtin_amdgcn_readfirstlane((int)f); \
                while (fu != (unsigned)((CH) + 2)) fu = lds_poll(flg + nslot); \
                asm volatile("" ::: "memory"); \
                SB_READ(MFN, DN, nslot); \
                nslot = (nslot == SB_DEPTH - 1) ? 0 : nslot + 1; \
                f = *(const volatile LAS unsigned*)(flg + nslot); \
            } \
            __builtin_amdgcn_sched_barrier(0); \
            _Pragma("unroll") for (int jt = 0; jt < 4; ++jt) acc[jt] = __builtin_amdgcn_mfma_f32_16x16x32_bf16(__builtin_bit_cast(bf16x8, MF[jt][1]), __builtin_bit_cast(bf16x8, hb1), a_[jt], 0, 0, 0); \
            __builtin_amdgcn_sched_barrier(0); \
            if ((CH) + 1 < 128) { asm volatile("s_waitcnt lgkmcnt(0)" ::: "memory"); if (lane == 0) flg[16] = (unsigned)((CH) + 2); }        \
        }
        for (int ch = 0; ch < 128; ch += 2) {
            SB_STEP(ch, mfA, dA, mfB, dB)
            SB_STEP(ch + 1, mfB, dB, mfA, dA)
        }
#undef SB_STEP
#undef SB_READ
    } else {
        const int lw = wv - 1;
        int slot = lw, slot_f = lw, k = 0;
        for (int c = lw; c < 128; c += SB_NL, ++k) {
            if (c >= SB_DEPTH) { const unsigned need = (unsigned)(c - SB_DEPTH + 1); while (lds_poll(flg + 16) < need) __builtin_amdgcn_s_sleep(1); }
            asm volatile("" ::: "memory");
            sb_issue(CB.MQ + (u0 + c) * 16384, CB.DG + (u0 + c) * 8192, it, lane, lds0 + slot * SB_SLOT);
            slot += SB_NL; if (slot >= SB_DEPTH) slot -= SB_DEPTH;
            if (k >= SB_Q - 1) { wait_vm<10 * (SB_Q - 1)>();
                if (lane == 0) flg[slot_f] = (unsigned)(c - (SB_Q - 1) * SB_NL + 1);
                slot_f += SB_NL; if (slot_f >= SB_DEPTH) slot_f -= SB_DEPTH; }
        }
        const int clast = lw + (k - 1) * SB_NL;
#define SB_DRAIN(q) if (k > (q)) { wait_vm<10 * (q)>(); if (lane == 0) flg[slot_f] = (unsigned)(clast - (q) * SB_NL + 1); slot_f += SB_NL; if (slot_f >= SB_DEPTH) slot_f -= SB_DEPTH; }
        SB_DRAIN(4) SB_DRAIN(3) SB_DRAIN(2) SB_DRAIN(1) SB_DRAIN(0)
#undef SB_DRAIN
        static_assert(SB_Q == 6, "drain sequence is written for SB_Q = 6");
    }
    }
}

__device__ __forceinline__ float xsum_rows(float v, int lane) {
    v += __builtin_bit_cast(float, __builtin_amdgcn_ds_bpermute((lane ^ 16) << 2, __builtin_bit_cast(int, v)));
    v += __builtin_bit_cast(float, __builtin_amdgcn_ds_bpermute((lane ^ 32) << 2, __builtin_bit_cast(int, v)));
    return v;
}
__device__ __forceinline__ void p_chunkC(const Params& P, const bf16* proj, const ChunkBufs& CB, bf16* ymix, unsigned char* lds_, const int wv) {
    const int tid_ = wv * 64 + lane_fresh();
    const int h = wv, lane = tid_ & 63, fr = lane & 15, fq = lane >> 4;
    LAS unsigned char* GL0 = (LAS unsigned char*)lds_ + h * 16384 + lane * 16;
#pragma unroll
    for (int ks = 0; ks < 4; ++ks)
#pragma unroll
        for (int it = 0; it < 4; ++it) *(LAS bf16x8*)(GL0 + (ks * 4 + it) * 1024) = *(const bf16x8*)(CB.GLT + (size_t)(h * 64 + it * 16 + fr) * 128 + 32 * ks + 8 * fq);
    for (int k_ = 0; ; ++k_) {
        const int grp = blockIdx.x + gridDim.x * (k_ >> 2), tile = grp * 4 + (k_ & 3);
        if (grp >= NTOK / 64) break;
        const int lane_ = lane_fresh();
        const int lane = lane_, fr = lane & 15, fq = lane >> 4;
        const LAS unsigned char* GL = (const LAS unsigned char*)lds_ + h * 16384 + lane * 16;
        const int tq = tile & 3, ch = (tile >> 2) & 127, b = tile >> 9;
        const size_t unit = (size_t)(b * 8 + h) * 128 + ch;
        const size_t rowbase = (size_t)b * SEQ + ch * 64;
        const int t = tq * 16 + fr; const size_t row = rowbase + t;
        const bool first = (ch == 0 && t == 0);
        const size_t prow = first ? row : row - 1;
        const unsigned char* uYI = CB.YI + unit * 8192; const unsigned char* uMQ = CB.MQ + unit * 16384; const unsigned char* uH0 = CB.H0 + unit * 8192;
        f32x4 acc[4], gacc[4]; u32x4 qf[2], hf[4], sg[4];
#pragma unroll
        for (int it = 0; it < 4; ++it) { const u32x2 yr = *(const u32x2*)(uYI + (tq * 4 + it) * 512 + lane * 8); acc[it][0] = bflo(yr.x); acc[it][1] = bfhi(yr.x); acc[it][2] = bflo(yr.y); acc[it][3] = bfhi(yr.y); gacc[it] = (f32x4){0.f, 0.f, 0.f, 0.f}; }
#pragma unroll
        for (int ks = 0; ks < 2; ++ks) qf[ks] = *(const u32x4*)(uMQ + 8192 + t * 128 + (32 * ks + 8 * fq) * 2);
#pragma unroll
        for (int it = 0; it < 4; ++it) hf[it] = *(const u32x4*)(uH0 + it * 1024 + lane * 16);
#pragma unroll
        for (int ks = 0; ks < 4; ++ks) sg[ks] = *(const u32x4*)(CB.PRE + row * 256 + 128 + 32 * ks + 8 * fq);
        asm volatile("" ::: "memory");
#pragma unroll
        for (int it = 0; it < 4; ++it) acc[it] = __builtin_amdgcn_mfma_f32_16x16x32_bf16(__builtin_bit_cast(bf16x8, hf[it]), __builtin_bit_cast(bf16x8, qf[0]), acc[it], 0, 0, 0);
        asm volatile("" ::: "memory");
#pragma unroll
        for (int it = 0; it < 4; ++it) hf[it] = *(const u32x4*)(uH0 + (4 + it) * 1024 + lane * 16);
#pragma unroll
        for (int it = 0; it < 4; ++it) acc[it] = __builtin_amdgcn_mfma_f32_16x16x32_bf16(__builtin_bit_cast(bf16x8, hf[it]), __builtin_bit_cast(bf16x8, qf[1]), acc[it], 0, 0, 0);
#pragma unroll
        for (int ks = 0; ks < 4; ++ks) {
            asm volatile("" ::: "memory");
#pragma unroll
            for (int it = 0; it < 4; ++it) gacc[it] = __builtin_amdgcn_mfma_f32_16x16x32_bf16(*(const LAS bf16x8*)(GL + (ks * 4 + it) * 1024), __builtin_bit_cast(bf16x8, sg[ks]), gacc[it], 0, 0, 0);
        }
        float s = 0.f;
#pragma unroll
        for (int it = 0; it < 4; ++it) s += (acc[it][0] + acc[it][1]) + (acc[it][2] + acc[it][3]);
        s = xsum_rows(s, lane);
        const float mean = s * (1.f / 64.f);
        float q = 0.f;
#pragma unroll
        for (int it = 0; it < 4; ++it)
#pragma unroll
            for (int r = 0; r < 4; ++r) { const float d = acc[it][r] - mean; q += d * d; }
        q = xsum_rows(q, lane);
        const float rstd = 1.0f / sqrtf(q * (1.f / 64.f) + GN_EPS);
        asm volatile("" ::: "memory");
        u32x2 cv[4], pv[4];
#pragma unroll
        for (int it = 0; it < 4; ++it) { const int c = h * 64 + it * 16 + 4 * fq;
            cv[it] = *(const u32x2*)(proj + row * INC + 1024 + c); pv[it] = *(const u32x2*)(proj + prow * INC + 1024 + c); }
        const float bonus = CB.BON[row * 8 + h];
#pragma unroll
        for (int it = 0; it < 4; ++it) {
            const int c = h * 64 + it * 16 + 4 * fq;
            const float cvf[4] = {bflo(cv[it].x), bfhi(cv[it].x), bflo(cv[it].y), bfhi(cv[it].y)};
            const float pvf[4] = {first ? 0.f : bflo(pv[it].x), first ? 0.f : bfhi(pv[it].x), first ? 0.f : bflo(pv[it].y), first ? 0.f : bfhi(pv[it].y)};
            const f32x4 lg = *(const f32x4*)(P.lnx_g + c), lb = *(const f32x4*)(P.lnx_b + c), muv = *(const f32x4*)(P.rwkv_mu + 1024 + c);
            float o[4];
#pragma unroll
            for (int r = 0; r < 4; ++r) { const float v = cvf[r] + (pvf[r] - cvf[r]) * muv[r]; const float yn = (acc[it][r] - mean) * rstd * lg[r] + lb[r]; o[r] = (yn + bonus * v) * gacc[it][r]; }
            u32x2 w; w.x = pk2(o[0], o[1]); w.y = pk2(o[2], o[3]);
            *(u32x2*)(ymix + row * DM + c) = w;
        }
    }
}

struct AttnRaw { u32x4 k[3], v[3], q[2][2]; };
__device__ __forceinline__ void attn_issue(AttnRaw& R, const bf16* proj, int item, int tid, int wave, int lane) {
    const int kvh = item & 1, tile = (item >> 1) & 127, b = item >> 8, t0 = tile * 64, dc = tid & 7, fr = lane & 15, fq = lane >> 4;
    const size_t brow = (size_t)b * SEQ;
#pragma unroll
    for (int pass = 0; pass < 3; ++pass) {
        const int key = t0 - 128 + pass * 64 + (tid >> 3);
        const bf16* kp = proj + (brow + (key < 0 ? 0 : key)) * INC + 2304 + kvh * 64 + dc * 8;
        R.k[pass] = *(const u32x4*)kp; R.v[pass] = *(const u32x4*)(kp + 128);
    }
    const int head = kvh * 4 + (wave & 3);
#pragma unroll
    for (int qt = 0; qt < 2; ++qt)
#pragma unroll
        for (int ks = 0; ks < 2; ++ks) R.q[qt][ks] = *(const u32x4*)(proj + (brow + t0 + (wave >> 2) * 32 + qt * 16 + fr) * INC + RCOLS + head * 64 + 32 * ks + 8 * fq);
}
__device__ __forceinline__ void p_attn3(const Params& P, const bf16* proj, bf16* ymix, unsigned char* lds_, int first_blk, int nblk, int item_lo, int item_hi, const int wv) {
    if ((int)blockIdx.x < first_blk || (int)blockIdx.x >= first_blk + nblk) return;
    LAS unsigned char* L = (LAS unsigned char*)lds_;
    constexpr int KLD = 72, VLD = 200, O_KN = 0, O_VT = 192 * KLD * 2, O_BT = O_VT + 64 * VLD * 2, O_GK = O_BT + 4096, O_GQ = O_GK + 256;
    const int NITEM = item_hi;
    const int tid_ = wv * 64 + lane_fresh();
    const int tid = tid_, wave = wv, lane = tid & 63, fr = lane & 15, fq = lane >> 4, hq = wave & 3, qh = wave >> 2;
    LAS float* btab = (LAS float*)(L + O_BT);
    for (int i = tid_; i < 1024; i += 512) { const int dist = i & 127, hw = (i >> 7) & 3, kv = i >> 9; btab[i] = 1.4426950408889634f * P.rel_bias[(int)T5B[dist] * 8 + kv * 4 + hw]; }
    if (tid_ < 64) { *(LAS float*)(L + O_GK + tid_ * 4) = P.k_norm_g[tid_]; *(LAS float*)(L + O_GQ + tid_ * 4) = P.q_norm_g[tid_]; }
    float gqm = fabsf(P.q_norm_g[lane]), gkm = fabsf(P.k_norm_g[lane]);
    float bm0 = (lane < 32) ? fabsf(P.rel_bias[lane * 8 + hq]) : 0.f, bm1 = (lane < 32) ? fabsf(P.rel_bias[lane * 8 + 4 + hq]) : 0.f;
#pragma unroll
    for (int o = 1; o < 64; o <<= 1) { gqm = fmaxf(gqm, __shfl_xor(gqm, o)); gkm = fmaxf(gkm, __shfl_xor(gkm, o)); bm0 = fmaxf(bm0, __shfl_xor(bm0, o)); bm1 = fmaxf(bm1, __shfl_xor(bm1, o)); }
    const float mref0 = 8.0f * gqm * gkm + bm0, mref1 = 8.0f * gqm * gkm + bm1;
    const float sink0 = P.sinks[hq], sink1 = P.sinks[4 + hq];
    AttnRaw cur, nxt;
    const int item0 = item_lo + (int)blockIdx.x - first_blk;
    if (item0 < NITEM) attn_issue(cur, proj, item0, tid, wave, lane);
    for (int item = item0; item < NITEM; item += nblk) {
        const int kvh = item & 1, tile = (item >> 1) & 127, b = item >> 8, t0 = tile * 64, head = kvh * 4 + hq;
        const size_t brow = (size_t)b * SEQ;
        __syncthreads();
        { const int dc = tid & 7;
          const f32x4 g0 = *(const LAS f32x4*)(L + O_GK + dc * 32), g1 = *(const LAS f32x4*)(L + O_GK + dc * 32 + 16);
#pragma unroll
          for (int pass = 0; pass < 3; ++pass) {
              const int kl = pass * 64 + (tid >> 3), key = t0 - 128 + kl;
              const u32x4 zero4 = (u32x4){0u, 0u, 0u, 0u};
              const u32x4 raw = (key >= 0) ? cur.k[pass] : zero4, vraw = (key >= 0) ? cur.v[pass] : zero4;
              float f[8]; float ss = 0.f;
#pragma unroll
              for (int e = 0; e < 4; ++e) { f[2 * e] = bflo(raw[e]); f[2 * e + 1] = bfhi(raw[e]); ss += f[2 * e] * f[2 * e] + f[2 * e + 1] * f[2 * e + 1]; }
              ss = sum8(ss);
              const float rs = 1.0f / sqrtf(ss * (1.f / 64.f) + NORM_EPS);
              u32x4 o; o.x = pk2(f[0] * rs * g0[0], f[1] * rs * g0[1]); o.y = pk2(f[2] * rs * g0[2], f[3] * rs * g0[3]); o.z = pk2(f[4] * rs * g1[0], f[5] * rs * g1[1]); o.w = pk2(f[6] * rs * g1[2], f[7] * rs * g1[3]);
              *(LAS u32x4*)(L + O_KN + (kl * KLD + dc * 8) * 2) = o;
#pragma unroll
              for (int e = 0; e < 4; ++e) { *(LAS unsigned short*)(L + O_VT + ((dc * 8 + 2 * e) * VLD + kl) * 2) = (unsigned short)(vraw[e] & 0xffffu); *(LAS unsigned short*)(L + O_VT + ((dc * 8 + 2 * e + 1) * VLD + kl) * 2) = (unsigned short)(vraw[e] >> 16); }
          } }
        const float MREF = kvh ? mref1 : mref0;
        const float sinkterm = fexp((kvh ? sink1 : sink0) - MREF);
        const u32x4 q00 = cur.q[0][0], q01 = cur.q[0][1], q10 = cur.q[1][0], q11 = cur.q[1][1];
        if (item + nblk < NITEM) attn_issue(nxt, proj, item + nblk, tid, wave, lane);
        __syncthreads();
#pragma unroll 1
        for (int qt = 0; qt < 2; ++qt) {
            const int tq0 = qh * 32 + qt * 16, tq = tq0 + fr, kt0 = tq0 >> 4;
            const size_t row = brow + t0 + tq;
            bf16x8 qfrag[2];
            { u32x4 qraw[2]; qraw[0] = qt ? q10 : q00; qraw[1] = qt ? q11 : q01; float ss = 0.f;
#pragma unroll
              for (int ks = 0; ks < 2; ++ks) {
#pragma unroll
                  for (int e = 0; e < 4; ++e) { const float lo = bflo(qraw[ks][e]), hi = bfhi(qraw[ks][e]); ss += lo * lo + hi * hi; } }
              ss += __shfl_xor(ss, 16); ss += __shfl_xor(ss, 32);
              const float rs = (0.125f * 1.4426950408889634f) / sqrtf(ss * (1.f / 64.f) + NORM_EPS);
#pragma unroll
              for (int ks = 0; ks < 2; ++ks) { const f32x4 g0 = *(const LAS f32x4*)(L + O_GQ + (32 * ks + 8 * fq) * 4), g1 = *(const LAS f32x4*)(L + O_GQ + (32 * ks + 8 * fq + 4) * 4);
                  u32x4 o; o.x = pk2(bflo(qraw[ks][0]) * rs * g0[0], bfhi(qraw[ks][0]) * rs * g0[1]); o.y = pk2(bflo(qraw[ks][1]) * rs * g0[2], bfhi(qraw[ks][1]) * rs * g0[3]);
                  o.z = pk2(bflo(qraw[ks][2]) * rs * g1[0], bfhi(qraw[ks][2]) * rs * g1[1]); o.w = pk2(bflo(qraw[ks][3]) * rs * g1[2], bfhi(qraw[ks][3]) * rs * g1[3]);
                  qfrag[ks] = __builtin_bit_cast(bf16x8, o); } }
            u32x2 ppk[9]; float lsum = 0.f;
            const float nm = -1.4426950408889634f * MREF;
            const f32x4 sinit = (f32x4){nm, nm, nm, nm};
            const LAS float* bt = btab + kvh * 512 + hq * 128 + (128 + fr - 4 * fq);
            const bool lowt = (t0 < 128);
#pragma unroll
            for (int m = 0; m < 9; ++m) {
                const int kt = kt0 + m;
                f32x4 s = sinit;
#pragma unroll
                for (int ks = 0; ks < 2; ++ks) { const bf16x8 kf = *(const LAS bf16x8*)(L + O_KN + ((16 * kt + fr) * KLD + 32 * ks + 8 * fq) * 2); s = __builtin_amdgcn_mfma_f32_16x16x32_bf16(kf, qfrag[ks], s, 0, 0, 0); }
                float p[4];
#pragma unroll
                for (int r = 0; r < 4; ++r) {
                    const int doff = 16 * m + r;
                    float pv = __builtin_amdgcn_exp2f(s[r] + bt[-doff]);
                    if (m == 0) pv = (fr < 4 * fq + r) ? pv : 0.f;
                    if (m == 8) pv = (fr >= 4 * fq + r) ? pv : 0.f;
                    if (lowt) pv = (t0 - 128 + 16 * kt + 4 * fq + r >= 0) ? pv : 0.f;
                    p[r] = pv; lsum += pv; }
                ppk[m].x = pk2(p[0], p[1]); ppk[m].y = pk2(p[2], p[3]);
            }
            f32x4 o[4];
#pragma unroll
            for (int dt = 0; dt < 4; ++dt) o[dt] = (f32x4){0.f, 0.f, 0.f, 0.f};
#pragma unroll
            for (int mm = 0; mm < 5; ++mm) {
                u32x4 pf; pf.x = ppk[2 * mm].x; pf.y = ppk[2 * mm].y;
                if (mm < 4) { pf.z = ppk[2 * mm + 1].x; pf.w = ppk[2 * mm + 1].y; } else { pf.z = 0u; pf.w = 0u; }
#pragma unroll
                for (int dt = 0; dt < 4; ++dt) {
                    const LAS unsigned char* vp = L + O_VT + ((16 * dt + fr) * VLD + 16 * (kt0 + 2 * mm) + 4 * fq) * 2;
                    const u32x2 v0 = *(const LAS u32x2*)vp; u32x2 v1; v1.x = 0u; v1.y = 0u;
                    if (mm < 4) v1 = *(const LAS u32x2*)(vp + 32);
                    u32x4 vf; vf.x = v0.x; vf.y = v0.y; vf.z = v1.x; vf.w = v1.y;
                    o[dt] = __builtin_amdgcn_mfma_f32_16x16x32_bf16(__builtin_bit_cast(bf16x8, vf), __builtin_bit_cast(bf16x8, pf), o[dt], 0, 0, 0);
                }
            }
            lsum += __shfl_xor(lsum, 16); lsum += __shfl_xor(lsum, 32);
            const float inv = 1.0f / (lsum + sinkterm);
#pragma unroll
            for (int dt = 0; dt < 4; ++dt) { u32x2 w; w.x = pk2(o[dt][0] * inv, o[dt][1] * inv); w.y = pk2(o[dt][2] * inv, o[dt][3] * inv);
                *(u32x2*)(ymix + row * DM + 512 + head * 64 + 16 * dt + 4 * fq) = w; }
        }
        cur = nxt;
    }
}

constexpr int LDS_BYTES = 163840;
#define GRID_SYNC() xcd_barrier(bar)
__global__ void __launch_bounds__(512, 2) fwd_megakernel(Params P) {
    extern __shared__ __attribute__((aligned(16))) unsigned char lds[];
    cg::grid_group grid = cg::this_grid();
    const int wv = __builtin_amdgcn_readfirstlane((int)(threadIdx.x >> 6));
    float* ldsf = (float*)lds;
    volatile LAS unsigned* MISC = (volatile LAS unsigned*)((LAS unsigned char*)lds + LDS_BYTES - 256);
    if (threadIdx.x < 32) MISC[threadIdx.x] = 0u;
    __syncthreads();
    XcdBarrier bar = xcd_barrier_post((unsigned*)(P.ws + WS_CTL) + 4096, MISC + 8, wv);
    unsigned char* ws = P.ws; float* out = P.out;
    float* mod = (float*)(ws + WS_MOD); float* SSQ = (float*)(ws + WS_SSQ); float* CGU = (float*)(ws + WS_CGU); float* C1 = (float*)(ws + WS_C1); float* RSTD1 = (float*)(ws + WS_RSTD1);
    bf16* Win_t = (bf16*)(ws + WS_WIN); bf16* Wout_t = (bf16*)(ws + WS_WOUT); bf16* Wgu_t = (bf16*)(ws + WS_WGU); bf16* Wdn_t = (bf16*)(ws + WS_WDN);
    bf16* H1 = (bf16*)(ws + WS_XB); bf16* PROJ = (bf16*)(ws + WS_PROJ); bf16* YMIX = (bf16*)(ws + WS_YMIX); bf16* H2 = (bf16*)(ws + WS_H2); bf16* ACT = (bf16*)(ws + WS_PROJ);
    ChunkBufs CB; CB.DG = (unsigned char*)out; CB.YI = (unsigned char*)out + (size_t)32 * MiB; CB.MQ = (unsigned char*)out + (size_t)64 * MiB; CB.H0 = ws + WS_H2; CB.BON = (float*)(ws + WS_BON); CB.PRE = (const bf16*)(ws + WS_PRE);
    CB.WLT = (const bf16*)(ws + WS_LORA); CB.ALT = CB.WLT + 512 * 64; CB.GLT = CB.ALT + 512 * 64;

    float* par = (float*)(ws + WS_PAR);
    { const int gt = blockIdx.x * 512 + wv * 64 + lane_fresh();
      if (gt < 1792) par[PO_MU + gt] = P.rwkv_mu[gt];
      if (gt < 512) { par[PO_W0 + gt] = P.w0[gt]; par[PO_A0 + gt] = P.a0[gt]; par[PO_KK + gt] = P.k_k[gt]; par[PO_KA + gt] = P.k_a[gt]; par[PO_RK + gt] = P.r_k[gt]; par[PO_LG + gt] = P.lnx_g[gt]; par[PO_LB + gt] = P.lnx_b[gt]; }
      if (gt < 64) { par[PO_QG + gt] = P.q_norm_g[gt]; par[PO_KG + gt] = P.k_norm_g[gt]; }
      if (gt < 8) par[PO_SINK + gt] = P.sinks[gt];
      if (gt < 256) par[PO_RB + gt] = P.rel_bias[gt];
      if (gt < 1024) { par[PO_N1 + gt] = P.norm1_g[gt]; par[PO_N2 + gt] = P.norm2_g[gt]; } }
    p_mod(P, mod, ldsf, wv);
    p_xb(P.x, H1, RSTD1, wv);
    p_transposes(P, Win_t, Wout_t, Wgu_t, Wdn_t, (bf16*)CB.WLT, (bf16*)CB.ALT, (bf16*)CB.GLT, ldsf, wv);
    if (gridDim.y == 0x7fff) grid.sync();
    GRID_SYNC();
    p_fold(P.w_in, P.w_gate, P.w_up, par + PO_N1, par + PO_N2, mod, Win_t, C1, Wgu_t, CGU, ldsf, wv);
    GRID_SYNC();
    { pg8::Gemm g; g.A = H1; g.Bt = Win_t; g.M = NTOK; g.N = INC; g.K = DM; g.pad = 0; g.bstride = (size_t)INC * DM * 2; pg8::StaticOrder S; S.init(NTOK, INC, gridDim.x, blockIdx.x, 2);
      EpiStoreBf16Norm E; E.O = PROJ; E.rstd = RSTD1; E.cvec = C1; E.ldc = INC; E.pad = 0;
      pg8::gemm_phase<EpiStoreBf16Norm, pg8::StaticOrder, true, true>((PG8_LAS unsigned char*)lds, g, S, E, wv); }
    GRID_SYNC();
    const Params Q = { P.x, nullptr, nullptr, nullptr, nullptr, nullptr, par + PO_MU, par + PO_W0, nullptr, par + PO_A0, nullptr, nullptr, par + PO_KK, par + PO_KA, par + PO_RK, par + PO_LG, par + PO_LB,
                       par + PO_QG, par + PO_KG, par + PO_SINK, par + PO_RB, nullptr, nullptr, nullptr, nullptr, nullptr, nullptr, nullptr };
    p_pre(Q, PROJ, (bf16*)(ws + WS_PRE), wv);
    p_attn3(Q, PROJ, YMIX, lds, 0, gridDim.x, 0, 512, wv);
    GRID_SYNC();
    p_chunkA(Q, PROJ, CB, lds, wv);
    GRID_SYNC();
    p_chunkB(CB, lds, wv);
    { const int fb = (gridDim.x >= 256) ? 128 : 0;
      p_attn3(Q, PROJ, YMIX, lds, fb, gridDim.x - fb, 512, 1024, wv); }
    GRID_SYNC();
    p_chunkC(Q, PROJ, CB, YMIX, lds, wv);
    GRID_SYNC();
    { pg8::Gemm g; g.A = YMIX; g.Bt = Wout_t; g.M = NTOK; g.N = DM; g.K = DM; g.pad = 0; g.bstride = 0; pg8::StaticOrder S; S.init(NTOK, DM, gridDim.x, blockIdx.x);
      EpiResidNormB E; E.base = H1; E.gate = mod + 2 * DM; E.hb = H2; E.ssq = SSQ;
      pg8::gemm_phase<EpiResidNormB, pg8::StaticOrder, true, true>((PG8_LAS unsigned char*)lds, g, S, E, wv); }
    GRID_SYNC();
    { pg8::Gemm g; g.A = H2; g.Bt = Wgu_t; g.M = NTOK; g.N = 2 * DFF; g.K = DM; g.pad = 0; g.bstride = (size_t)2 * DFF * DM * 2; pg8::StaticOrder S; S.init(NTOK, 2 * DFF, gridDim.x, blockIdx.x);
      EpiSwigluNorm E; E.act = ACT; E.ssq = SSQ; E.cgu = CGU;
      pg8::gemm_phase<EpiSwigluNorm, pg8::StaticOrder, true, true>((PG8_LAS unsigned char*)lds, g, S, E, wv); }
    GRID_SYNC();
    { pg8::Gemm g; g.A = ACT; g.Bt = Wdn_t; g.M = NTOK; g.N = DM; g.K = DFF; g.pad = 0; g.bstride = 0; pg8::StaticOrder S; S.init(NTOK, DM, gridDim.x, blockIdx.x);
      EpiFinalB E; E.hb = H2; E.out = out; E.gate = mod + 5 * DM;
      pg8::gemm_phase<EpiFinalB, pg8::StaticOrder, true, true>((PG8_LAS unsigned char*)lds, g, S, E, wv); }
}

extern "C" void kernel_launch(void* const* d_in, const int* in_sizes, int n_in, void* d_out, int out_size, void* d_ws, size_t ws_size, hipStream_t stream) {
    static int grid_blocks = 0;
    if (grid_blocks == 0) {
        if (n_in != 26 || in_sizes[0] != NTOK * DM || out_size != NTOK * DM || ws_size < WS_END) { fprintf(stderr, "kernel_launch: unexpected shapes (n_in %d, ws %zu)\n", n_in, ws_size); grid_blocks = -1; return; }
        int dev = 0, cus = 0, per_cu = 0;
        (void)hipGetDevice(&dev);
        (void)hipDeviceGetAttribute(&cus, hipDeviceAttributeMultiprocessorCount, dev);
        if (hipFuncSetAttribute((const void*)fwd_megakernel, hipFuncAttributeMaxDynamicSharedMemorySize, LDS_BYTES) != hipSuccess) { fprintf(stderr, "kernel_launch: hipFuncSetAttribute failed\n"); grid_blocks = -1; return; }
        if (hipOccupancyMaxActiveBlocksPerMultiprocessor(&per_cu, (const void*)fwd_megakernel, 512, LDS_BYTES) != hipSuccess || per_cu < 1) { fprintf(stderr, "kernel_launch: occupancy query failed (%d)\n", per_cu); grid_blocks = -1; return; }
        grid_blocks = cus * 1;
    }
    if (grid_blocks < 0) return;
    (void)hipMemsetAsync((unsigned char*)d_ws + WS_CTL, 0, CTL_ZERO_BYTES, stream);
    Params p; memset(&p, 0, sizeof(p));
    const float** pp = (const float**)&p;
    for (int i = 0; i < 26; ++i) pp[i] = (const float*)d_in[i];
    p.out = (float*)d_out; p.ws = (unsigned char*)d_ws;
    void* args[] = {&p};
    hipError_t e = hipLaunchCooperativeKernel((const void*)fwd_megakernel, dim3(grid_blocks), dim3(512), args, LDS_BYTES, stream);
    if (e != hipSuccess) fprintf(stderr, "cooperative launch failed: %s (grid %d)\n", hipGetErrorString(e), grid_blocks);
}
```

Measured before the change: 1.103 ms.

## Prefetch epilogue params into LDS, batch loads, and overlap attention issue

Several independent latency-hiding changes. GEMM epilogues that need per-row rstd and per-column bias now prefetch them for the next tile into a per-wave LDS area while the mainloop runs. The residual epilogue software-pipelines its bf16 base loads, and p_mod batches weight loads into registers with a 384-wide layout. The first attention tile is issued before p_pre, one grid sync is replaced by a local barrier when the grid is 256 blocks, and some loads become non-temporal or are cached in LDS. Together these add register and LDS pressure, and dropping the grid sync depends on the data dependencies staying block-local at that grid size.

```diff
diff --git a/kernel.hip b/kernel.hip
--- a/kernel.hip
+++ b/kernel.hip
@@ -32,6 +32,9 @@
 };
 
 __device__ __forceinline__ unsigned cvt_pk_bf16(float lo, float hi) { unsigned r; asm volatile("v_cvt_pk_bf16_f32 %0, %1, %2" : "=v"(r) : "v"(lo), "v"(hi)); return r; }
+struct NoPre {};
+template <class E, bool H> struct PreOf { typedef NoPre type; };
+template <class E> struct PreOf<E, true> { typedef typename E::Pre type; };
 template <class Epi, class Sched, bool ALIGN_EPI = false, bool SP2 = false>
 __device__ __forceinline__ void gemm_phase(PG8_LAS unsigned char* lds, const Gemm g, const Sched& S, const Epi& E, const int wv) {
     int lane__; asm volatile("v_mbcnt_lo_u32_b32 %0, -1, 0\n\tv_mbcnt_hi_u32_b32 %0, -1, %0" : "=v"(lane__)); const int tid_ = wv * 64 + lane__;
@@ -60,6 +63,9 @@
 #define PG8_SCHED __builtin_amdgcn_sched_barrier(0)
     Unit cur, nxt; int ui = 0;
     if (!S.next(0, cur)) return;
+    PG8_LAS float* epl = (PG8_LAS float*)(lds + STAGE_BYTES) + wid * 256;
+    typename PreOf<Epi, Epi::HAS_PRE>::type p0;
+    if constexpr (Epi::HAS_PRE) E.pre_load(p0, cur, wr, wc, fr, fq);
     f32x4 acc[2][2][4][2];
 #pragma unroll
     for (int a = 0; a < 2; ++a)
@@ -76,12 +82,14 @@
         PG8_STAGE(PG8_SB(0, 0), cB, voffB); PG8_STAGE(PG8_SB(0, 1), cB + hstep, voffB); PG8_STAGE(PG8_SA(0, 0), cA, voffA); PG8_STAGE(PG8_SA(0, 1), cA + hstep, voffA);
         if (wr == 1) PG8_BAR;
         PG8_WAIT_V(2); PG8_BAR;
+        if constexpr (Epi::HAS_PRE) E.pre_store(p0, fr, fq, epl);
         PG8_STAGE(PG8_SB(1, 0), cB + kstep, voffB); PG8_STAGE(PG8_SA(1, 0), cA + kstep, voffA); PG8_STAGE(PG8_SB(1, 1), cB + hstep + kstep, voffB);
         PG8_WAIT_V(6); PG8_BAR;
     } else {
         PG8_STAGE(PG8_SB(0, 0), cB, voffB); PG8_STAGE(PG8_SA(0, 0), cA, voffA); PG8_STAGE(PG8_SB(0, 1), cB + hstep, voffB); PG8_STAGE(PG8_SA(0, 1), cA + hstep, voffA);
         if (wr == 1) PG8_BAR;
         PG8_WAIT_V(4); PG8_BAR;
+        if constexpr (Epi::HAS_PRE) E.pre_store(p0, fr, fq, epl);
         PG8_STAGE(PG8_SB(1, 0), cB + kstep, voffB); PG8_STAGE(PG8_SA(1, 0), cA + kstep, voffA); PG8_STAGE(PG8_SB(1, 1), cB + hstep + kstep, voffB);
         PG8_WAIT_V(6); PG8_BAR;
     }
@@ -123,7 +131,12 @@
             }
         }
         if constexpr (ALIGN_EPI) { if (wr == 0) PG8_BAR; }
-        if constexpr (!Epi::AFTER_DRAIN) { E(acc, cur, wr, wc, fr, fq); S.done(cur); }
+        if constexpr (!Epi::AFTER_DRAIN) {
+            if constexpr (Epi::HAS_PRE) { typename Epi::Pre pn; if (has_next) E.pre_load(pn, nxt, wr, wc, fr, fq);
+                E(acc, cur, wr, wc, fr, fq, epl);
+                if (has_next) E.pre_store(pn, fr, fq, epl); }
+            else E(acc, cur, wr, wc, fr, fq);
+            S.done(cur); }
         if (!has_next) break;
 #pragma unroll
         for (int a = 0; a < 2; ++a)
@@ -275,7 +288,7 @@
 }
 using pg8::Unit;
 struct EpiStoreBf16 {
-    static constexpr bool PERM = true, AFTER_DRAIN = false;
+    static constexpr bool PERM = true, AFTER_DRAIN = false, HAS_PRE = false;
     bf16* O; int ldc; int pad;
     __device__ __forceinline__ void operator()(const f32x4 (&acc)[2][2][4][2], const Unit& u, int wr, int wc, int fr, int fq) const {
         const int row0 = u.pm * 256 + wr * 64 + fr, col0 = u.pn * 256 + wc * 32 + 8 * fq;
@@ -290,7 +303,7 @@
     }
 };
 struct EpiResid {
-    static constexpr bool PERM = false, AFTER_DRAIN = false;
+    static constexpr bool PERM = false, AFTER_DRAIN = false, HAS_PRE = false;
     const float* base; float* out; const float* gate;
     __device__ __forceinline__ void operator()(const f32x4 (&acc)[2][2][4][2], const Unit& u, int wr, int wc, int fr, int fq) const {
         const int b = u.pm >> 5, col0 = u.pn * 256 + wc * 32 + 4 * fq;
@@ -306,7 +319,7 @@
     }
 };
 struct EpiSwiglu {
-    static constexpr bool PERM = true, AFTER_DRAIN = false;
+    static constexpr bool PERM = true, AFTER_DRAIN = false, HAS_PRE = false;
     bf16* act;
     __device__ __forceinline__ void operator()(const f32x4 (&acc)[2][2][4][2], const Unit& u, int wr, int wc, int fr, int fq) const {
         const int row0 = u.pm * 256 + wr * 64 + fr, col0 = u.pn * 128 + wc * 32 + 8 * fq;
@@ -323,7 +336,7 @@
 
 
 struct EpiResidNorm {
-    static constexpr bool PERM = false, AFTER_DRAIN = false;
+    static constexpr bool PERM = false, AFTER_DRAIN = false, HAS_PRE = false;
     const float* base; float* out; const float* gate; bf16* hb; float* ssq;
     __device__ __forceinline__ void operator()(const f32x4 (&acc)[2][2][4][2], const Unit& u, int wr, int wc, int fr, int fq) const {
         const int b = u.pm >> 5, col0 = u.pn * 256 + wc * 32 + 4 * fq;
@@ -351,17 +364,32 @@
     }
 };
 struct EpiSwigluNorm {
-    static constexpr bool PERM = true, AFTER_DRAIN = false;
+    static constexpr bool PERM = true, AFTER_DRAIN = false, HAS_PRE = true;
     bf16* act; const float* ssq; const float* cgu;
-    __device__ __forceinline__ void operator()(const f32x4 (&acc)[2][2][4][2], const Unit& u, int wr, int wc, int fr, int fq) const {
-        const int row0 = u.pm * 256 + wr * 64 + fr, col0 = u.pn * 128 + wc * 32 + 8 * fq, b = u.pm >> 5;
+    struct Pre { float rs[8]; f32x4 cv[4]; };
+    __device__ __forceinline__ void pre_load(Pre& p, const Unit& u, int wr, int wc, int fr, int fq) const {
+        const int row0 = u.pm * 256 + wr * 64 + fr, b = u.pm >> 5;
+#pragma unroll
+        for (int k = 0; k < 8; ++k) p.rs[k] = ssq[row0 + (k >> 2) * 128 + (k & 3) * 16];
         const float* cg = cgu + (size_t)b * (2 * DFF) + u.pn * 256 + wc * 32 + 8 * fq;
-        const f32x4 cg0 = *(const f32x4*)(cg), cg1 = *(const f32x4*)(cg + 4), cu0 = *(const f32x4*)(cg + 128), cu1 = *(const f32x4*)(cg + 132);
+        p.cv[0] = *(const f32x4*)(cg); p.cv[1] = *(const f32x4*)(cg + 4); p.cv[2] = *(const f32x4*)(cg + 128); p.cv[3] = *(const f32x4*)(cg + 132);
+    }
+    __device__ __forceinline__ void pre_store(const Pre& p, int fr, int fq, PG8_LAS float* epl) const {
+        if (fq == 0) {
+#pragma unroll
+            for (int k = 0; k < 8; ++k) epl[k * 16 + fr] = p.rs[k]; }
+        if (fr == 0) {
+#pragma unroll
+            for (int j = 0; j < 4; ++j) *(PG8_LAS f32x4*)(epl + 128 + (j * 4 + fq) * 4) = p.cv[j]; }
+    }
+    __device__ __forceinline__ void operator()(const f32x4 (&acc)[2][2][4][2], const Unit& u, int wr, int wc, int fr, int fq, const PG8_LAS float* epl) const {
+        const int row0 = u.pm * 256 + wr * 64 + fr, col0 = u.pn * 128 + wc * 32 + 8 * fq;
+        const f32x4 cg0 = *(const PG8_LAS f32x4*)(epl + 128 + (0 * 4 + fq) * 4), cg1 = *(const PG8_LAS f32x4*)(epl + 128 + (1 * 4 + fq) * 4), cu0 = *(const PG8_LAS f32x4*)(epl + 128 + (2 * 4 + fq) * 4), cu1 = *(const PG8_LAS f32x4*)(epl + 128 + (3 * 4 + fq) * 4);
 #pragma unroll
         for (int ai = 0; ai < 2; ++ai)
 #pragma unroll
             for (int m = 0; m < 4; ++m) { const int row = row0 + ai * 128 + m * 16;
-                const float rstd = 1.0f / sqrtf(ssq[row] * (1.f / DM) + NORM_EPS);
+                const float rstd = 1.0f / sqrtf(epl[(ai * 4 + m) * 16 + fr] * (1.f / DM) + NORM_EPS);
                 const f32x4 g0 = acc[ai][0][m][0] * rstd + cg0, g1 = acc[ai][0][m][1] * rstd + cg1, u0 = acc[ai][1][m][0] * rstd + cu0, u1 = acc[ai][1][m][1] * rstd + cu1; float r[8];
 #pragma unroll
                 for (int e = 0; e < 4; ++e) { r[e] = g0[e] * __builtin_amdgcn_rcpf(1.0f + __builtin_amdgcn_exp2f(-1.4426950408889634f * g0[e])) * u0[e]; r[4 + e] = g1[e] * __builtin_amdgcn_rcpf(1.0f + __builtin_amdgcn_exp2f(-1.4426950408889634f * g1[e])) * u1[e]; }
@@ -371,7 +399,7 @@
 };
 
 struct EpiResidNormB {
-    static constexpr bool PERM = true, AFTER_DRAIN = false;
+    static constexpr bool PERM = true, AFTER_DRAIN = false, HAS_PRE = false;
     const bf16* base; const float* gate; bf16* hb; float* ssq;
     __device__ __forceinline__ void operator()(const f32x4 (&acc)[2][2][4][2], const Unit& u, int wr, int wc, int fr, int fq) const {
         const int b = u.pm >> 5, col0 = u.pn * 256 + wc * 32 + 8 * fq;
@@ -380,27 +408,37 @@
         for (int bj = 0; bj < 2; ++bj)
 #pragma unroll
             for (int n = 0; n < 2; ++n) gv[bj][n] = *(const f32x4*)(gate + b * NMOD + col0 + bj * 128 + n * 4);
-#pragma unroll
-        for (int ai = 0; ai < 2; ++ai)
-#pragma unroll
-            for (int m = 0; m < 4; ++m) {
-                const int row = u.pm * 256 + ai * 128 + wr * 64 + m * 16 + fr; float sq = 0.f;
-#pragma unroll
-                for (int bj = 0; bj < 2; ++bj) { const size_t off = (size_t)row * DM + col0 + bj * 128;
-                    const u32x4 xv = __builtin_nontemporal_load((const u32x4*)(base + off));
-                    f32x4 x0, x1; x0[0] = __builtin_bit_cast(float, xv.x << 16); x0[1] = __builtin_bit_cast(float, xv.x & 0xffff0000u); x0[2] = __builtin_bit_cast(float, xv.y << 16); x0[3] = __builtin_bit_cast(float, xv.y & 0xffff0000u);
-                    x1[0] = __builtin_bit_cast(float, xv.z << 16); x1[1] = __builtin_bit_cast(float, xv.z & 0xffff0000u); x1[2] = __builtin_bit_cast(float, xv.w << 16); x1[3] = __builtin_bit_cast(float, xv.w & 0xffff0000u);
-                    const f32x4 h0 = x0 + gv[bj][0] * acc[ai][bj][m][0], h1 = x1 + gv[bj][1] * acc[ai][bj][m][1];
-                    u32x4 w; w.x = pg8::cvt_pk_bf16(h0[0], h0[1]); w.y = pg8::cvt_pk_bf16(h0[2], h0[3]); w.z = pg8::cvt_pk_bf16(h1[0], h1[1]); w.w = pg8::cvt_pk_bf16(h1[2], h1[3]);
-                    *(u32x4*)(hb + off) = w;
-                    sq += ((h0[0] * h0[0] + h0[1] * h0[1]) + (h0[2] * h0[2] + h0[3] * h0[3])) + ((h1[0] * h1[0] + h1[1] * h1[1]) + (h1[2] * h1[2] + h1[3] * h1[3])); }
-                sq += __shfl_xor(sq, 16); sq += __shfl_xor(sq, 32);
-                if (fq == 0) atomicAdd(ssq + row, sq);
-            }
+        const size_t rbase = (size_t)(u.pm * 256 + wr * 64 + fr) * DM + col0;
+#define RES_OFF(r_) (rbase + (size_t)(((r_) >> 2) * 128 + ((r_) & 3) * 16) * DM)
+        u32x4 xw[4][2];
+#pragma unroll
+        for (int r = 0; r < 4; ++r)
+#pragma unroll
+            for (int bj = 0; bj < 2; ++bj) xw[r][bj] = __builtin_nontemporal_load((const u32x4*)(base + RES_OFF(r) + bj * 128));
+#pragma unroll
+        for (int r = 0; r < 8; ++r) {
+            const int ai = r >> 2, m = r & 3;
+            const int row = u.pm * 256 + ai * 128 + wr * 64 + m * 16 + fr; float sq = 0.f;
+#pragma unroll
+            for (int bj = 0; bj < 2; ++bj) { const size_t off = RES_OFF(r) + bj * 128;
+                const u32x4 xv = xw[r & 3][bj];
+                f32x4 x0, x1; x0[0] = __builtin_bit_cast(float, xv.x << 16); x0[1] = __builtin_bit_cast(float, xv.x & 0xffff0000u); x0[2] = __builtin_bit_cast(float, xv.y << 16); x0[3] = __builtin_bit_cast(float, xv.y & 0xffff0000u);
+                x1[0] = __builtin_bit_cast(float, xv.z << 16); x1[1] = __builtin_bit_cast(float, xv.z & 0xffff0000u); x1[2] = __builtin_bit_cast(float, xv.w << 16); x1[3] = __builtin_bit_cast(float, xv.w & 0xffff0000u);
+                const f32x4 h0 = x0 + gv[bj][0] * acc[ai][bj][m][0], h1 = x1 + gv[bj][1] * acc[ai][bj][m][1];
+                u32x4 w; w.x = pg8::cvt_pk_bf16(h0[0], h0[1]); w.y = pg8::cvt_pk_bf16(h0[2], h0[3]); w.z = pg8::cvt_pk_bf16(h1[0], h1[1]); w.w = pg8::cvt_pk_bf16(h1[2], h1[3]);
+                *(u32x4*)(hb + off) = w;
+                sq += ((h0[0] * h0[0] + h0[1] * h0[1]) + (h0[2] * h0[2] + h0[3] * h0[3])) + ((h1[0] * h1[0] + h1[1] * h1[1]) + (h1[2] * h1[2] + h1[3] * h1[3])); }
+            if (r + 4 < 8) {
+#pragma unroll
+                for (int bj = 0; bj < 2; ++bj) xw[r & 3][bj] = __builtin_nontemporal_load((const u32x4*)(base + RES_OFF(r + 4) + bj * 128)); }
+            sq += __shfl_xor(sq, 16); sq += __shfl_xor(sq, 32);
+            if (fq == 0) atomicAdd(ssq + row, sq);
+        }
+#undef RES_OFF
     }
 };
 struct EpiFinalB {
-    static constexpr bool PERM = true, AFTER_DRAIN = false;
+    static constexpr bool PERM = true, AFTER_DRAIN = false, HAS_PRE = false;
     const bf16* hb; float* out; const float* gate;
     __device__ __forceinline__ void operator()(const f32x4 (&acc)[2][2][4][2], const Unit& u, int wr, int wc, int fr, int fq) const {
         const int b = u.pm >> 5, col0 = u.pn * 256 + wc * 32 + 8 * fq;
@@ -426,19 +464,35 @@
 };
 
 struct EpiStoreBf16Norm {
-    static constexpr bool PERM = true, AFTER_DRAIN = false;
+    static constexpr bool PERM = true, AFTER_DRAIN = false, HAS_PRE = true;
     bf16* O; const float* rstd; const float* cvec; int ldc; int pad;
-    __device__ __forceinline__ void operator()(const f32x4 (&acc)[2][2][4][2], const Unit& u, int wr, int wc, int fr, int fq) const {
+    struct Pre { float rs[8]; f32x4 cv[4]; };
+    __device__ __forceinline__ void pre_load(Pre& p, const Unit& u, int wr, int wc, int fr, int fq) const {
         const int row0 = u.pm * 256 + wr * 64 + fr, col0 = u.pn * 256 + wc * 32 + 8 * fq, b = u.pm >> 5;
+#pragma unroll
+        for (int k = 0; k < 8; ++k) p.rs[k] = rstd[row0 + (k >> 2) * 128 + (k & 3) * 16];
+#pragma unroll
+        for (int j = 0; j < 4; ++j) p.cv[j] = *(const f32x4*)(cvec + (size_t)b * ldc + col0 + (j >> 1) * 128 + (j & 1) * 4);
+    }
+    __device__ __forceinline__ void pre_store(const Pre& p, int fr, int fq, PG8_LAS float* epl) const {
+        if (fq == 0) {
+#pragma unroll
+            for (int k = 0; k < 8; ++k) epl[k * 16 + fr] = p.rs[k]; }
+        if (fr == 0) {
+#pragma unroll
+            for (int j = 0; j < 4; ++j) *(PG8_LAS f32x4*)(epl + 128 + (j * 4 + fq) * 4) = p.cv[j]; }
+    }
+    __device__ __forceinline__ void operator()(const f32x4 (&acc)[2][2][4][2], const Unit& u, int wr, int wc, int fr, int fq, const PG8_LAS float* epl) const {
+        const int row0 = u.pm * 256 + wr * 64 + fr, col0 = u.pn * 256 + wc * 32 + 8 * fq;
         f32x4 cv[2][2];
 #pragma unroll
         for (int bj = 0; bj < 2; ++bj)
 #pragma unroll
-            for (int n = 0; n < 2; ++n) cv[bj][n] = *(const f32x4*)(cvec + (size_t)b * ldc + col0 + bj * 128 + n * 4);
+            for (int n = 0; n < 2; ++n) cv[bj][n] = *(const PG8_LAS f32x4*)(epl + 128 + ((bj * 2 + n) * 4 + fq) * 4);
 #pragma unroll
         for (int ai = 0; ai < 2; ++ai)
 #pragma unroll
-            for (int m = 0; m < 4; ++m) { const int row = row0 + ai * 128 + m * 16; const float rs = rstd[row]; bf16* rowp = O + (size_t)row * ldc + col0;
+            for (int m = 0; m < 4; ++m) { const int row = row0 + ai * 128 + m * 16; const float rs = epl[(ai * 4 + m) * 16 + fr]; bf16* rowp = O + (size_t)row * ldc + col0;
 #pragma unroll
                 for (int bj = 0; bj < 2; ++bj) { const f32x4 v0 = acc[ai][bj][m][0] * rs + cv[bj][0], v1 = acc[ai][bj][m][1] * rs + cv[bj][1]; u32x4 w;
                     w.x = pg8::cvt_pk_bf16(v0[0], v0[1]); w.y = pg8::cvt_pk_bf16(v0[2], v0[3]); w.z = pg8::cvt_pk_bf16(v1[0], v1[1]); w.w = pg8::cvt_pk_bf16(v1[2], v1[3]);
@@ -457,25 +511,35 @@
 __device__ __forceinline__ void p_mod(const Params& P, float* mod, float* lds, const int wv) {
     float (*sc)[64] = (float (*)[64])lds;
     const int tid = wv * 64 + lane_fresh();
-    for (int it = blockIdx.x; it < 12 * 16; it += gridDim.x) {
-        const int nb = it % 12, kc = it / 12;
+    for (int it = blockIdx.x; it < 16 * 16; it += gridDim.x) {
+        const int nb = it & 15, kc = it >> 4;
+        const int n = nb * 384 + (tid < 384 ? tid : 0);
+        float w[32];
+#pragma unroll
+        for (int k = 0; k < 32; ++k) w[k] = __builtin_nontemporal_load(P.w_ada + (size_t)(kc * 64 + k) * NMOD + n);
         __syncthreads();
         if (tid < 256) { const int b = tid >> 6, k = tid & 63; sc[b][k] = siluf_(P.c[b * DM + kc * 64 + k]); }
         __syncthreads();
-        const int n = nb * 512 + tid;
         float a0 = 0.f, a1 = 0.f, a2 = 0.f, a3 = 0.f;
-#pragma unroll 8
-        for (int k = 0; k < 64; ++k) { const float w = P.w_ada[(size_t)(kc * 64 + k) * NMOD + n]; a0 += sc[0][k] * w; a1 += sc[1][k] * w; a2 += sc[2][k] * w; a3 += sc[3][k] * w; }
+#pragma unroll
+        for (int k = 0; k < 32; ++k) { a0 += sc[0][k] * w[k]; a1 += sc[1][k] * w[k]; a2 += sc[2][k] * w[k]; a3 += sc[3][k] * w[k]; }
+#pragma unroll
+        for (int k = 0; k < 32; ++k) w[k] = __builtin_nontemporal_load(P.w_ada + (size_t)(kc * 64 + 32 + k) * NMOD + n);
+#pragma unroll
+        for (int k = 0; k < 32; ++k) { a0 += sc[0][32 + k] * w[k]; a1 += sc[1][32 + k] * w[k]; a2 += sc[2][32 + k] * w[k]; a3 += sc[3][32 + k] * w[k]; }
         if (kc == 0) { const float bb = P.b_ada[n]; a0 += bb; a1 += bb; a2 += bb; a3 += bb; }
-        atomicAdd(mod + 0 * NMOD + n, a0); atomicAdd(mod + 1 * NMOD + n, a1); atomicAdd(mod + 2 * NMOD + n, a2); atomicAdd(mod + 3 * NMOD + n, a3);
+        if (tid < 384) { atomicAdd(mod + 0 * NMOD + n, a0); atomicAdd(mod + 1 * NMOD + n, a1); atomicAdd(mod + 2 * NMOD + n, a2); atomicAdd(mod + 3 * NMOD + n, a3); }
     }
 }
 
 __device__ __forceinline__ int rowmap(int n, int mode) { return mode == 0 ? n : ((n >> 7) * 256 + (mode == 2 ? 128 : 0) + (n & 127)); }
 __device__ __forceinline__ void transpose_item(const float* W, int K, int N, bf16* WT, int mode, float* scr, int item, int lane) {
     const int nblk = N / 32, kb = item / nblk, nb = item % nblk, k0 = 64 * kb, n0 = 32 * nb;
-#pragma unroll 8
-    for (int i = 0; i < 32; ++i) { const int kk = 2 * i + (lane >> 5); scr[kk * 33 + (lane & 31)] = W[(size_t)(k0 + kk) * N + n0 + (lane & 31)]; }
+    { float wv_[32];
+#pragma unroll
+      for (int i = 0; i < 32; ++i) wv_[i] = __builtin_nontemporal_load(W + (size_t)(k0 + 2 * i + (lane >> 5)) * N + n0 + (lane & 31));
+#pragma unroll
+      for (int i = 0; i < 32; ++i) scr[(2 * i + (lane >> 5)) * 33 + (lane & 31)] = wv_[i]; }
     LDS_WAIT();
     const int c = lane & 7;
 #pragma unroll
@@ -521,54 +585,87 @@
 }
 
 
-__device__ __forceinline__ void fold_item(const float* W, int N, int NT, const float* g, const float* mod, int shift_off, int scale_off, bf16* WT, float* cvec, int mode, float* scr, int item, int lane) {
+struct FoldRaw { float wv[32]; f32x4 vsc, vsh, vg; };
+__device__ __forceinline__ void fold_issue(FoldRaw& R, const float* W, int N, const float* g, const float* mod, int shift_off, int scale_off, int item, int lane) {
+    const int nblk = N / 32, kb = item / nblk, nb = item % nblk, k0 = 64 * kb, n0 = 32 * nb;
+#pragma unroll
+    for (int i = 0; i < 32; ++i) R.wv[i] = __builtin_nontemporal_load(W + (size_t)(k0 + 2 * i + (lane >> 5)) * N + n0 + (lane & 31));
+    R.vsc = *(const f32x4*)(mod + (lane >> 4) * NMOD + scale_off + k0 + (lane & 15) * 4);
+    R.vsh = *(const f32x4*)(mod + (lane >> 4) * NMOD + shift_off + k0 + (lane & 15) * 4);
+    R.vg = *(const f32x4*)(g + k0 + (lane & 15) * 4);
+}
+__device__ __forceinline__ void fold_finish(const FoldRaw& R, int N, int NT, bf16* WT, float* cvec, int mode, float* scr, int item, int lane) {
     constexpr int K = DM;
     const int nblk = N / 32, kb = item / nblk, nb = item % nblk, k0 = 64 * kb, n0 = 32 * nb;
-#pragma unroll 8
-    for (int i = 0; i < 32; ++i) { const int kk = 2 * i + (lane >> 5); scr[kk * 33 + (lane & 31)] = W[(size_t)(k0 + kk) * N + n0 + (lane & 31)]; }
+    float* aux = scr + 64 * 33;
+#pragma unroll
+    for (int i = 0; i < 32; ++i) scr[(2 * i + (lane >> 5)) * 33 + (lane & 31)] = R.wv[i];
+    *(f32x4*)(aux + lane * 4) = R.vsc; *(f32x4*)(aux + 256 + lane * 4) = R.vsh; if (lane < 16) *(f32x4*)(aux + 512 + lane * 4) = R.vg;
     LDS_WAIT();
     const int c = lane & 7;
+    const f32x4 g0_ = *(const f32x4*)(aux + 512 + 8 * c), g1_ = *(const f32x4*)(aux + 512 + 8 * c + 4);
 #pragma unroll 1
     for (int b = 0; b < 4; ++b) {
-        const float* sc = mod + b * NMOD + scale_off + k0 + 8 * c;
         float G[8];
-#pragma unroll
-        for (int q = 0; q < 8; ++q) G[q] = g[k0 + 8 * c + q] * (1.0f + sc[q]);
+        { const f32x4 s0_ = *(const f32x4*)(aux + b * 64 + 8 * c), s1_ = *(const f32x4*)(aux + b * 64 + 8 * c + 4);
+#pragma unroll
+          for (int q = 0; q < 4; ++q) { G[q] = g0_[q] * (1.0f + s0_[q]); G[4 + q] = g1_[q] * (1.0f + s1_[q]); } }
 #pragma unroll
         for (int j = 0; j < 4; ++j) { const int n = (lane >> 3) + 8 * j; const float* s = scr + (8 * c) * 33 + n;
             u32x4 o; o.x = pk2(s[0 * 33] * G[0], s[1 * 33] * G[1]); o.y = pk2(s[2 * 33] * G[2], s[3 * 33] * G[3]); o.z = pk2(s[4 * 33] * G[4], s[5 * 33] * G[5]); o.w = pk2(s[6 * 33] * G[6], s[7 * 33] * G[7]);
             *(u32x4*)(WT + (size_t)b * NT * K + (size_t)rowmap(n0 + n, mode) * K + k0 + 8 * c) = o; }
-        const float* sh = mod + b * NMOD + shift_off + k0 + (lane >> 5) * 32;
+        const float* sh = aux + 256 + b * 64 + (lane >> 5) * 32;
         float a = 0.f;
-#pragma unroll 8
-        for (int q = 0; q < 32; ++q) a += sh[q] * scr[((lane >> 5) * 32 + q) * 33 + (lane & 31)];
+#pragma unroll
+        for (int q4 = 0; q4 < 8; ++q4) { const f32x4 hv = *(const f32x4*)(sh + 4 * q4);
+#pragma unroll
+            for (int e = 0; e < 4; ++e) a += hv[e] * scr[((lane >> 5) * 32 + 4 * q4 + e) * 33 + (lane & 31)]; }
         a += __shfl_xor(a, 32);
         if (lane < 32) atomicAdd(cvec + (size_t)b * NT + rowmap(n0 + lane, mode), a);
     }
     LDS_WAIT();
 }
+#define FOLD_DISPATCH(it, CALL_G, CALL_U, CALL_I) { if ((it) < I_G) { CALL_G; } else if ((it) < 2 * I_G) { CALL_U; } else { CALL_I; } }
 __device__ __forceinline__ void p_fold(const float* w_in, const float* w_gate, const float* w_up, const float* g1, const float* g2, const float* mod, bf16* Win_b, float* c1, bf16* Wgu_b, float* cgu, float* lds, const int wv) {
     const int wave = wv, lane = lane_fresh();
-    float* scr = lds + 1024 + wave * (64 * 33);
-    constexpr int I_G = (DM / 64) * (DFF / 32), I_IN = (DM / 64) * (INC / 32);
-    for (int it = blockIdx.x * 8 + wave; it < 2 * I_G + I_IN; it += gridDim.x * 8) {
-        if (it < I_G) fold_item(w_gate, DFF, 2 * DFF, g2, mod, 3 * DM, 4 * DM, Wgu_b, cgu, 1, scr, it, lane);
-        else if (it < 2 * I_G) fold_item(w_up, DFF, 2 * DFF, g2, mod, 3 * DM, 4 * DM, Wgu_b, cgu, 2, scr, it - I_G, lane);
-        else fold_item(w_in, INC, INC, g1, mod, 0, DM, Win_b, c1, 0, scr, it - 2 * I_G, lane);
-    }
-}
+    float* scr = lds + 1024 + wave * (64 * 33 + 576);
+    constexpr int I_G = (DM / 64) * (DFF / 32), I_IN = (DM / 64) * (INC / 32), NITM = 2 * I_G + I_IN;
+    const int step = gridDim.x * 8;
+    for (int it = blockIdx.x * 8 + wave; it < NITM; it += 2 * step) {
+        const int it2 = it + step; const bool two = it2 < NITM;
+        FoldRaw RA, RB;
+        FOLD_DISPATCH(it, fold_issue(RA, w_gate, DFF, g2, mod, 3 * DM, 4 * DM, it, lane), fold_issue(RA, w_up, DFF, g2, mod, 3 * DM, 4 * DM, it - I_G, lane), fold_issue(RA, w_in, INC, g1, mod, 0, DM, it - 2 * I_G, lane))
+        if (two) FOLD_DISPATCH(it2, fold_issue(RB, w_gate, DFF, g2, mod, 3 * DM, 4 * DM, it2, lane), fold_issue(RB, w_up, DFF, g2, mod, 3 * DM, 4 * DM, it2 - I_G, lane), fold_issue(RB, w_in, INC, g1, mod, 0, DM, it2 - 2 * I_G, lane))
+        FOLD_DISPATCH(it, fold_finish(RA, DFF, 2 * DFF, Wgu_b, cgu, 1, scr, it, lane), fold_finish(RA, DFF, 2 * DFF, Wgu_b, cgu, 2, scr, it - I_G, lane), fold_finish(RA, INC, INC, Win_b, c1, 0, scr, it - 2 * I_G, lane))
+        if (two) FOLD_DISPATCH(it2, fold_finish(RB, DFF, 2 * DFF, Wgu_b, cgu, 1, scr, it2, lane), fold_finish(RB, DFF, 2 * DFF, Wgu_b, cgu, 2, scr, it2 - I_G, lane), fold_finish(RB, INC, INC, Win_b, c1, 0, scr, it2 - 2 * I_G, lane))
+    }
+}
+#undef FOLD_DISPATCH
 __device__ __forceinline__ void p_xb(const float* x, bf16* xb, float* rstd1, const int wv) {
     const int wave = wv, lane = lane_fresh();
-    for (int row = blockIdx.x * 8 + wave; row < NTOK; row += gridDim.x * 8) {
-        const f32x4* xr = (const f32x4*)(x + (size_t)row * DM) + lane;
-        f32x4 v[4]; float s = 0.f;
-#pragma unroll
-        for (int j = 0; j < 4; ++j) { v[j] = __builtin_nontemporal_load(xr + 64 * j); s += (v[j].x * v[j].x + v[j].y * v[j].y) + (v[j].z * v[j].z + v[j].w * v[j].w); }
+    const int stride = gridDim.x * 8;
+    int row = blockIdx.x * 8 + wave;
+    f32x4 v[4], nv[4], nv2[4];
+    if (row < NTOK) { const f32x4* xr = (const f32x4*)(x + (size_t)row * DM) + lane;
+#pragma unroll
+        for (int j = 0; j < 4; ++j) v[j] = __builtin_nontemporal_load(xr + 64 * j); }
+    if (row + stride < NTOK) { const f32x4* xr = (const f32x4*)(x + (size_t)(row + stride) * DM) + lane;
+#pragma unroll
+        for (int j = 0; j < 4; ++j) nv[j] = __builtin_nontemporal_load(xr + 64 * j); }
+    for (; row < NTOK; row += stride) {
+        if (row + 2 * stride < NTOK) { const f32x4* xr = (const f32x4*)(x + (size_t)(row + 2 * stride) * DM) + lane;
+#pragma unroll
+            for (int j = 0; j < 4; ++j) nv2[j] = __builtin_nontemporal_load(xr + 64 * j); }
+        float s = 0.f;
+#pragma unroll
+        for (int j = 0; j < 4; ++j) s += (v[j].x * v[j].x + v[j].y * v[j].y) + (v[j].z * v[j].z + v[j].w * v[j].w);
         s = wave_sum(s);
         if (lane == 0) rstd1[row] = 1.0f / sqrtf(s * (1.f / DM) + NORM_EPS);
         unsigned long long* o8 = (unsigned long long*)(xb + (size_t)row * DM) + lane;
 #pragma unroll
         for (int j = 0; j < 4; ++j) o8[64 * j] = (unsigned long long)pk2(v[j].x, v[j].y) | ((unsigned long long)pk2(v[j].z, v[j].w) << 32);
+#pragma unroll
+        for (int j = 0; j < 4; ++j) { v[j] = nv[j]; nv[j] = nv2[j]; }
     }
 }
 
@@ -609,24 +706,30 @@
 __device__ __forceinline__ void p_pre(const Params& P, const bf16* proj, bf16* PRE, const int wv) {
     const int lane = lane_fresh(), c0 = (lane & 31) * 8;
     const f32x4 m0 = *(const f32x4*)(P.rwkv_mu + 1536 + c0), m1 = *(const f32x4*)(P.rwkv_mu + 1536 + c0 + 4);
-    for (int rp = blockIdx.x * 8 + wv; rp < NTOK / 2; rp += gridDim.x * 8) {
-        const int row = rp * 2 + (lane >> 5);
-        const bool first = (row & (SEQ - 1)) == 0;
-        const u32x4 cu = *(const u32x4*)(proj + (size_t)row * INC + 1536 + c0);
-        const u32x4 prv = *(const u32x4*)(proj + (size_t)(first ? row : row - 1) * INC + 1536 + c0);
-        float v[8];
-#pragma unroll
-        for (int e = 0; e < 4; ++e) { const float c_lo = bflo(cu[e]), c_hi = bfhi(cu[e]), p_lo = first ? 0.f : bflo(prv[e]), p_hi = first ? 0.f : bfhi(prv[e]);
-            const float mlo = (e < 2) ? m0[2 * e] : m1[2 * e - 4], mhi = (e < 2) ? m0[2 * e + 1] : m1[2 * e - 3];
-            v[2 * e] = c_lo + (p_lo - c_lo) * mlo; v[2 * e + 1] = c_hi + (p_hi - c_hi) * mhi; }
-        if (c0 < 64) {
-#pragma unroll
-            for (int e = 0; e < 8; ++e) v[e] = ftanh(v[e]); }
-        else if (c0 >= 128) {
-#pragma unroll
-            for (int e = 0; e < 8; ++e) v[e] = fsigmoid(v[e]); }
-        u32x4 o; o.x = pk2(v[0], v[1]); o.y = pk2(v[2], v[3]); o.z = pk2(v[4], v[5]); o.w = pk2(v[6], v[7]);
-        *(u32x4*)(PRE + (size_t)row * 256 + c0) = o;
+    const bool own = gridDim.x == 256;
+    const int stride = own ? 8 : gridDim.x * 8;
+    for (int rp0 = own ? 64 * (int)blockIdx.x + wv : (int)blockIdx.x * 8 + wv; rp0 < (own ? 64 * ((int)blockIdx.x + 1) : NTOK / 2); rp0 += 8 * stride) {
+        u32x4 cu[8], prv[8];
+#pragma unroll
+        for (int i = 0; i < 8; ++i) { const int rp = rp0 + i * stride;
+            if (rp < NTOK / 2) { const int row = rp * 2 + (lane >> 5); const bool first = (row & (SEQ - 1)) == 0;
+                cu[i] = *(const u32x4*)(proj + (size_t)row * INC + 1536 + c0); prv[i] = *(const u32x4*)(proj + (size_t)(first ? row : row - 1) * INC + 1536 + c0); } }
+#pragma unroll
+        for (int i = 0; i < 8; ++i) { const int rp = rp0 + i * stride;
+            if (rp < NTOK / 2) { const int row = rp * 2 + (lane >> 5); const bool first = (row & (SEQ - 1)) == 0;
+                float v[8];
+#pragma unroll
+                for (int e = 0; e < 4; ++e) { const float c_lo = bflo(cu[i][e]), c_hi = bfhi(cu[i][e]), p_lo = first ? 0.f : bflo(prv[i][e]), p_hi = first ? 0.f : bfhi(prv[i][e]);
+                    const float mlo = (e < 2) ? m0[2 * e] : m1[2 * e - 4], mhi = (e < 2) ? m0[2 * e + 1] : m1[2 * e - 3];
+                    v[2 * e] = c_lo + (p_lo - c_lo) * mlo; v[2 * e + 1] = c_hi + (p_hi - c_hi) * mhi; }
+                if (c0 < 64) {
+#pragma unroll
+                    for (int e = 0; e < 8; ++e) v[e] = ftanh(v[e]); }
+                else if (c0 >= 128) {
+#pragma unroll
+                    for (int e = 0; e < 8; ++e) v[e] = fsigmoid(v[e]); }
+                u32x4 o; o.x = pk2(v[0], v[1]); o.y = pk2(v[2], v[3]); o.z = pk2(v[4], v[5]); o.w = pk2(v[6], v[7]);
+                *(u32x4*)(PRE + (size_t)row * 256 + c0) = o; } }
     }
 }
 struct RawLd { u32x4 xw, xa, k_c, k_p, r_c, r_p, v_c, v_p; bf16x8 wf0, wf1; };
@@ -645,24 +748,28 @@
     const int tid = tid_, wave = wv, lane = tid & 63, fr = lane & 15, fq = lane >> 4;
     LAS float* wsum = (LAS float*)(L + O_WSUM);
     LAS float* egc = (LAS float*)(L + O_EGC);
-    constexpr int O_XW = O_ARK, O_XA = O_TM, O_ZW = O_AABF, O_ZA = O_AAK, ZLD = 68, O_PB = O_ARK;
+    constexpr int O_XW = O_PT, O_XA = O_TM, O_ZW = O_AABF, O_ZA = O_AAK, ZLD = 68, O_PB = O_ARK;
     constexpr int O_AABH = O_PT, O_TMT = O_NAT_A, O_ZT1 = O_NAT_B, O_ZT2 = O_NAT_K;
-    constexpr int RLD = 72, O_RAWR = O_NAT_A, O_RAWK = O_RAWR + 65 * RLD * 2, O_RAWV = O_RAWK + 65 * RLD * 2;
-    static_assert(O_RAWV + 65 * RLD * 2 <= O_TR_A, "raw staging fits the natural arrays");
+    constexpr int RLD = 72, O_RAWR = O_NAT_A, O_RAWK = O_NAT_B, O_RAWV = O_TR_A, O_RAWX = O_PARX;
+    static_assert(3 * RLD * 2 <= 512, "predecessor rows fit the parameter slot");
     RawLd cur, nxt;
     {
         LAS float* par = (LAS float*)(L + O_PAR); const int c = tid_;
         par[0 * 512 + c] = P.rwkv_mu[c]; par[1 * 512 + c] = P.rwkv_mu[512 + c]; par[2 * 512 + c] = P.rwkv_mu[1024 + c]; par[3 * 512 + c] = P.r_k[c];
         par[4 * 512 + c] = P.w0[c]; par[5 * 512 + c] = P.a0[c]; par[6 * 512 + c] = P.k_k[c]; par[7 * 512 + c] = P.k_a[c];
     }
-    if ((int)blockIdx.x < BATCH * 8 * 128) chunk_issue(cur, proj, CB, blockIdx.x, tid);
-    for (int unit = blockIdx.x; unit < BATCH * 8 * 128; unit += gridDim.x) {
+    const bool own = gridDim.x == 256;
+    const int nun = own ? 16 : ((BATCH * 8 * 128 - (int)blockIdx.x + (int)gridDim.x - 1) / (int)gridDim.x);
+#define UNIT_OF(k_) (own ? (((2 * (int)blockIdx.x + ((k_) >> 3)) >> 7) * 8 + ((k_) & 7)) * 128 + ((2 * (int)blockIdx.x + ((k_) >> 3)) & 127) : (int)blockIdx.x + (k_) * (int)gridDim.x)
+    if (nun > 0) chunk_issue(cur, proj, CB, UNIT_OF(0), tid);
+    __syncthreads();
+    for (int uk = 0; uk < nun; ++uk) {
+        const int unit = UNIT_OF(uk);
         const int ch = unit & 127, h = (unit >> 7) & 7, b = unit >> 10;
         const size_t rowbase = (size_t)b * SEQ + ch * 64;
         const int tidl_ = wv * 64 + lane_fresh();
         const int tid = tidl_, lane = tid & 63, fr = lane & 15, fq = lane >> 4;
         unsigned char* const uDG = CB.DG + (size_t)unit * 8192; unsigned char* const uYI = CB.YI + (size_t)unit * 8192; unsigned char* const uMQ = CB.MQ + (size_t)unit * 16384;
-        __syncthreads();
         {
             const int t = tid >> 3, kc = (tid & 7) * 8;
             const bool first = (ch == 0 && t == 0);
@@ -680,8 +787,8 @@
                 ss = sum8(ss);
                 if ((tid & 7) == 0) *(LAS float*)(L + O_RN + t * 4) = 1.0f / fmaxf(sqrtf(ss), 1e-12f);
             }
-            *(LAS u32x4*)(L + O_RAWR + ((t + 1) * RLD + kc) * 2) = cur.r_c; *(LAS u32x4*)(L + O_RAWK + ((t + 1) * RLD + kc) * 2) = cur.k_c; *(LAS u32x4*)(L + O_RAWV + ((t + 1) * RLD + kc) * 2) = cur.v_c;
-            if (t == 0) { *(LAS u32x4*)(L + O_RAWR + kc * 2) = r_p; *(LAS u32x4*)(L + O_RAWK + kc * 2) = k_p; *(LAS u32x4*)(L + O_RAWV + kc * 2) = v_p; }
+            *(LAS u32x4*)(L + O_RAWR + (t * RLD + kc) * 2) = cur.r_c; *(LAS u32x4*)(L + O_RAWK + (t * RLD + kc) * 2) = cur.k_c; *(LAS u32x4*)(L + O_RAWV + (t * RLD + kc) * 2) = cur.v_c;
+            if (t == 0) { *(LAS u32x4*)(L + O_RAWX + kc * 2) = r_p; *(LAS u32x4*)(L + O_RAWX + (RLD + kc) * 2) = k_p; *(LAS u32x4*)(L + O_RAWX + (2 * RLD + kc) * 2) = v_p; }
         }
         const int j = lane, tg = wave, col = h * 64 + j;
         const size_t row0 = rowbase + tg * 8;
@@ -700,12 +807,15 @@
             }
         }
         __syncthreads();
-        if (unit + (int)gridDim.x < BATCH * 8 * 128) chunk_issue(nxt, proj, CB, unit + gridDim.x, tid);
+        if (uk + 1 < nun) chunk_issue(nxt, proj, CB, UNIT_OF(uk + 1), tid);
         {
             float lw[8], kp[8], kk[8], bb[8], r[8], v[8];
             float pr_[9], pk_[9], pv_[9];
 #pragma unroll
-            for (int q = 0; q < 9; ++q) { pr_[q] = bf2f(*(const LAS unsigned short*)(L + O_RAWR + ((tg * 8 + q) * RLD + j) * 2)); pk_[q] = bf2f(*(const LAS unsigned short*)(L + O_RAWK + ((tg * 8 + q) * RLD + j) * 2)); pv_[q] = bf2f(*(const LAS unsigned short*)(L + O_RAWV + ((tg * 8 + q) * RLD + j) * 2)); }
+            for (int q = 1; q < 9; ++q) { pr_[q] = bf2f(*(const LAS unsigned short*)(L + O_RAWR + ((tg * 8 + q - 1) * RLD + j) * 2)); pk_[q] = bf2f(*(const LAS unsigned short*)(L + O_RAWK + ((tg * 8 + q - 1) * RLD + j) * 2)); pv_[q] = bf2f(*(const LAS unsigned short*)(L + O_RAWV + ((tg * 8 + q - 1) * RLD + j) * 2)); }
+            {
+                const int oR0 = (tg == 0) ? O_RAWX : O_RAWR + (tg * 8 - 1) * RLD * 2, oK0 = (tg == 0) ? O_RAWX + RLD * 2 : O_RAWK + (tg * 8 - 1) * RLD * 2, oV0 = (tg == 0) ? O_RAWX + 2 * RLD * 2 : O_RAWV + (tg * 8 - 1) * RLD * 2;
+                pr_[0] = bf2f(*(const LAS unsigned short*)(L + oR0 + j * 2)); pk_[0] = bf2f(*(const LAS unsigned short*)(L + oK0 + j * 2)); pv_[0] = bf2f(*(const LAS unsigned short*)(L + oV0 + j * 2)); }
             const LAS float* par = (const LAS float*)(L + O_PAR) + col;
             const float mur = par[0], muk = par[512], muv = par[1024], rk = par[1536], w0 = par[2048], a0 = par[2560], kkc = par[3072], kac = par[3584];
             const float nw0 = -1.4426950408889634f * w0, na0 = -1.4426950408889634f * a0, kc1 = 1.0f - kac;
@@ -931,10 +1041,13 @@
     }
 }
 
+#undef UNIT_OF
 constexpr int SB_NL = 2, SB_Q = 6, SB_DEPTH = 14, SB_SLOT = 10240, SB_FLAGS = SB_DEPTH * SB_SLOT;
 static_assert((SB_Q - 1) * SB_NL < SB_DEPTH && SB_Q * 10 <= 63 && SB_DEPTH % SB_NL == 0 && SB_FLAGS + 128 <= 163840, "ring geometry");
 __device__ __forceinline__ void glds16(const void* gsrc, unsigned lds_dst) { unsigned keep;
     asm volatile("s_mov_b32 %0, m0\n\ts_mov_b32 m0, %2\n\ts_nop 0\n\tglobal_load_lds_dwordx4 %1, off\n\ts_mov_b32 m0, %0" : "=&s"(keep) : "v"(gsrc), "s"(lds_dst) : "memory"); }
+__device__ __forceinline__ void glds16_nt(const void* gsrc, unsigned lds_dst) { unsigned keep;
+    asm volatile("s_mov_b32 %0, m0\n\ts_mov_b32 m0, %2\n\ts_nop 0\n\tglobal_load_lds_dwordx4 %1, off nt\n\ts_mov_b32 m0, %0" : "=&s"(keep) : "v"(gsrc), "s"(lds_dst) : "memory"); }
 __device__ __forceinline__ void sb_issue(const unsigned char* uMQ, const unsigned char* uDG, int it, int lane, unsigned slot_addr) {
     const int fr = lane & 15, fq = lane >> 4;
 #pragma unroll
@@ -944,7 +1057,7 @@
             glds16(uMQ + (jt * 16 + fr) * 128 + (32 * ks + 8 * fq) * 2, (unsigned)__builtin_amdgcn_readfirstlane((int)(slot_addr + (jt * 2 + ks) * 1024)));
 #pragma unroll
     for (int p = 0; p < 2; ++p)
-        glds16(uDG + it * 2048 + p * 1024 + lane * 16, (unsigned)__builtin_amdgcn_readfirstlane((int)(slot_addr + 8192 + p * 1024)));
+        glds16_nt(uDG + it * 2048 + p * 1024 + lane * 16, (unsigned)__builtin_amdgcn_readfirstlane((int)(slot_addr + 8192 + p * 1024)));
 }
 __device__ __forceinline__ unsigned lds_poll(const LAS unsigned* p) { return (unsigned)__builtin_amdgcn_readfirstlane((int)*(const volatile LAS unsigned*)p); }
 template <int N> __device__ __forceinline__ void wait_vm() { asm volatile("s_waitcnt vmcnt(%0)" :: "n"(N) : "memory"); }
@@ -1036,6 +1149,9 @@
     for (int ks = 0; ks < 4; ++ks)
 #pragma unroll
         for (int it = 0; it < 4; ++it) *(LAS bf16x8*)(GL0 + (ks * 4 + it) * 1024) = *(const bf16x8*)(CB.GLT + (size_t)(h * 64 + it * 16 + fr) * 128 + 32 * ks + 8 * fq);
+    if (lane < 48) { const int a_ = lane >> 4, idx = lane & 15, c_ = h * 64 + (idx >> 2) * 16 + 4 * (idx & 3);
+        const float* srcp = (a_ == 0) ? P.lnx_g : ((a_ == 1) ? P.lnx_b : P.rwkv_mu + 1024);
+        *(LAS f32x4*)((LAS unsigned char*)lds_ + 131072 + h * 1024 + lane * 16) = *(const f32x4*)(srcp + c_); }
     for (int k_ = 0; ; ++k_) {
         const int grp = blockIdx.x + gridDim.x * (k_ >> 2), tile = grp * 4 + (k_ & 3);
         if (grp >= NTOK / 64) break;
@@ -1095,7 +1211,8 @@
             const int c = h * 64 + it * 16 + 4 * fq;
             const float cvf[4] = {bflo(cv[it].x), bfhi(cv[it].x), bflo(cv[it].y), bfhi(cv[it].y)};
             const float pvf[4] = {first ? 0.f : bflo(pv[it].x), first ? 0.f : bfhi(pv[it].x), first ? 0.f : bflo(pv[it].y), first ? 0.f : bfhi(pv[it].y)};
-            const f32x4 lg = *(const f32x4*)(P.lnx_g + c), lb = *(const f32x4*)(P.lnx_b + c), muv = *(const f32x4*)(P.rwkv_mu + 1024 + c);
+            const LAS unsigned char* PL = (const LAS unsigned char*)lds_ + 131072 + h * 1024 + (it * 4 + fq) * 16;
+            const f32x4 lg = *(const LAS f32x4*)(PL), lb = *(const LAS f32x4*)(PL + 256), muv = *(const LAS f32x4*)(PL + 512);
             float o[4];
 #pragma unroll
             for (int r = 0; r < 4; ++r) { const float v = cvf[r] + (pvf[r] - cvf[r]) * muv[r]; const float yn = (acc[it][r] - mean) * rstd * lg[r] + lb[r]; o[r] = (yn + bonus * v) * gacc[it][r]; }
@@ -1121,7 +1238,8 @@
 #pragma unroll
         for (int ks = 0; ks < 2; ++ks) R.q[qt][ks] = *(const u32x4*)(proj + (brow + t0 + (wave >> 2) * 32 + qt * 16 + fr) * INC + RCOLS + head * 64 + 32 * ks + 8 * fq);
 }
-__device__ __forceinline__ void p_attn3(const Params& P, const bf16* proj, bf16* ymix, unsigned char* lds_, int first_blk, int nblk, int item_lo, int item_hi, const int wv) {
+template <bool PRE_ISSUED>
+__device__ __forceinline__ void p_attn3(const Params& P, const bf16* proj, bf16* ymix, unsigned char* lds_, int first_blk, int nblk, int item_lo, int item_hi, const int wv, const AttnRaw& pre) {
     if ((int)blockIdx.x < first_blk || (int)blockIdx.x >= first_blk + nblk) return;
     LAS unsigned char* L = (LAS unsigned char*)lds_;
     constexpr int KLD = 72, VLD = 200, O_KN = 0, O_VT = 192 * KLD * 2, O_BT = O_VT + 64 * VLD * 2, O_GK = O_BT + 4096, O_GQ = O_GK + 256;
@@ -1129,7 +1247,13 @@
     const int tid_ = wv * 64 + lane_fresh();
     const int tid = tid_, wave = wv, lane = tid & 63, fr = lane & 15, fq = lane >> 4, hq = wave & 3, qh = wave >> 2;
     LAS float* btab = (LAS float*)(L + O_BT);
-    for (int i = tid_; i < 1024; i += 512) { const int dist = i & 127, hw = (i >> 7) & 3, kv = i >> 9; btab[i] = 1.4426950408889634f * P.rel_bias[(int)T5B[dist] * 8 + kv * 4 + hw]; }
+    AttnRaw cur, nxt;
+    const int item0 = item_lo + (int)blockIdx.x - first_blk;
+    if constexpr (PRE_ISSUED) cur = pre;
+    else if (item0 < NITEM) attn_issue(cur, proj, item0, tid, wave, lane);
+    { const int dist = tid_ & 127, hw = (tid_ >> 7) & 3, bk = (int)T5B[dist] * 8 + hw;
+      const float r0 = P.rel_bias[bk], r1 = P.rel_bias[bk + 4];
+      btab[tid_] = 1.4426950408889634f * r0; btab[tid_ + 512] = 1.4426950408889634f * r1; }
     if (tid_ < 64) { *(LAS float*)(L + O_GK + tid_ * 4) = P.k_norm_g[tid_]; *(LAS float*)(L + O_GQ + tid_ * 4) = P.q_norm_g[tid_]; }
     float gqm = fabsf(P.q_norm_g[lane]), gkm = fabsf(P.k_norm_g[lane]);
     float bm0 = (lane < 32) ? fabsf(P.rel_bias[lane * 8 + hq]) : 0.f, bm1 = (lane < 32) ? fabsf(P.rel_bias[lane * 8 + 4 + hq]) : 0.f;
@@ -1137,9 +1261,6 @@
     for (int o = 1; o < 64; o <<= 1) { gqm = fmaxf(gqm, __shfl_xor(gqm, o)); gkm = fmaxf(gkm, __shfl_xor(gkm, o)); bm0 = fmaxf(bm0, __shfl_xor(bm0, o)); bm1 = fmaxf(bm1, __shfl_xor(bm1, o)); }
     const float mref0 = 8.0f * gqm * gkm + bm0, mref1 = 8.0f * gqm * gkm + bm1;
     const float sink0 = P.sinks[hq], sink1 = P.sinks[4 + hq];
-    AttnRaw cur, nxt;
-    const int item0 = item_lo + (int)blockIdx.x - first_blk;
-    if (item0 < NITEM) attn_issue(cur, proj, item0, tid, wave, lane);
     for (int item = item0; item < NITEM; item += nblk) {
         const int kvh = item & 1, tile = (item >> 1) & 127, b = item >> 8, t0 = tile * 64, head = kvh * 4 + hq;
         const size_t brow = (size_t)b * SEQ;
@@ -1270,14 +1391,17 @@
     GRID_SYNC();
     const Params Q = { P.x, nullptr, nullptr, nullptr, nullptr, nullptr, par + PO_MU, par + PO_W0, nullptr, par + PO_A0, nullptr, nullptr, par + PO_KK, par + PO_KA, par + PO_RK, par + PO_LG, par + PO_LB,
                        par + PO_QG, par + PO_KG, par + PO_SINK, par + PO_RB, nullptr, nullptr, nullptr, nullptr, nullptr, nullptr, nullptr };
+    AttnRaw a0;
+    { const int ln = lane_fresh(); if ((int)blockIdx.x < 512) attn_issue(a0, PROJ, blockIdx.x, wv * 64 + ln, wv, ln); }
     p_pre(Q, PROJ, (bf16*)(ws + WS_PRE), wv);
-    p_attn3(Q, PROJ, YMIX, lds, 0, gridDim.x, 0, 512, wv);
-    GRID_SYNC();
+    p_attn3<true>(Q, PROJ, YMIX, lds, 0, gridDim.x, 0, 512, wv, a0);
+    if (gridDim.x == 256) { asm volatile("s_waitcnt vmcnt(0)" ::: "memory"); __syncthreads(); }
+    else GRID_SYNC();
     p_chunkA(Q, PROJ, CB, lds, wv);
     GRID_SYNC();
     p_chunkB(CB, lds, wv);
     { const int fb = (gridDim.x >= 256) ? 128 : 0;
-      p_attn3(Q, PROJ, YMIX, lds, fb, gridDim.x - fb, 512, 1024, wv); }
+      p_attn3<false>(Q, PROJ, YMIX, lds, fb, gridDim.x - fb, 512, 1024, wv, a0); }
     GRID_SYNC();
     p_chunkC(Q, PROJ, CB, YMIX, lds, wv);
     GRID_SYNC();
```

New measurement: 1.067 ms, median of 2. 3.3% less time.
